# Optimization experiments

Measured on AMD Instinct MI355X. Metric: run time of the kernel, lower is better.

## Reference

```python
"""Two-layer interleaved hybrid decoder trunk (causal).

Layer 0: macaron half-step SwiGLU -> Griffin recurrent block (RG-LRU) -> macaron half-step SwiGLU.
Layer 1: macaron half-step SwiGLU -> LongNet-style mixture of dilated sliding-window attentions
         (QK-norm, shared T5 relative-position bias, groups merged by softmax denominators) -> half-step SwiGLU.
Input  x: (BATCH, SEQ, D_MODEL) float32.  Output: (BATCH, SEQ, D_MODEL).
"""
import math
import jax, jax.numpy as jnp
from jax import lax

D_MODEL = 1024
BATCH = 8
SEQ = 2048
DEPTH = 2

N_MIXERS = 2
N_A_LAYERS = (DEPTH + 1) // 2
N_B_LAYERS = DEPTH // 2
RMS_EPS = 1e-6

D_FF = 2816
FFN_RES = 0.5

D_RNN = 1280
N_RNN_BLOCKS = 10
RNN_BLOCK = D_RNN // N_RNN_BLOCKS
CONV_WIDTH = 4
LRU_C = 8.0

HEAD_DIM = 64
HEADS_PER_GROUP = D_MODEL // HEAD_DIM
DILATION_GROUPS = ((128, 1), (512, 4), (2048, 16))
N_GROUPS = len(DILATION_GROUPS)
N_ATT_HEADS = N_GROUPS * HEADS_PER_GROUP
QKV_WIDTH = 3 * N_ATT_HEADS * HEAD_DIM
ATT_OUT_WIDTH = HEADS_PER_GROUP * HEAD_DIM
N_BUCKETS = 32
MAX_DISTANCE = 2048


def rms_norm(x, g):
    xf = x.astype(jnp.float32)
    y = xf * lax.rsqrt(jnp.mean(xf * xf, axis=-1, keepdims=True) + RMS_EPS)
    return (y * g.astype(jnp.float32)).astype(x.dtype)


def swiglu(x, w_in, w_out):
    gate, up = jnp.split(x @ w_in, 2, axis=-1)
    return (jax.nn.silu(gate) * up) @ w_out


def rglru_mixer(x, w_in, conv_w, conv_b, w_a, b_a, w_x, b_x, lam, w_out):
    B, S, _ = x.shape
    gate, u = jnp.split(x @ w_in, 2, axis=-1)
    up = jnp.pad(u, ((0, 0), (CONV_WIDTH - 1, 0), (0, 0)))
    conv = conv_b
    for k in range(CONV_WIDTH):
        conv = conv + up[:, k:k + S] * conv_w[k]
    uf = conv.astype(jnp.float32)
    ub = uf.reshape(B, S, N_RNN_BLOCKS, RNN_BLOCK)
    r = jax.nn.sigmoid(jnp.einsum('bsnc,ncd->bsnd', ub, w_a.astype(jnp.float32)).reshape(B, S, D_RNN) + b_a.astype(jnp.float32))
    i = jax.nn.sigmoid(jnp.einsum('bsnc,ncd->bsnd', ub, w_x.astype(jnp.float32)).reshape(B, S, D_RNN) + b_x.astype(jnp.float32))
    log_a = -LRU_C * r * jax.nn.softplus(-lam.astype(jnp.float32))
    a = jnp.exp(log_a)
    b = jnp.sqrt(-jnp.expm1(2.0 * log_a)) * (i * uf)

    def combine(left, right):
        a1, b1 = left
        a2, b2 = right
        return a1 * a2, a2 * b1 + b2

    _, h = lax.associative_scan(combine, (a, b), axis=1)
    y = h.astype(x.dtype) * jax.nn.gelu(gate)
    return y @ w_out


def t5_causal_bucket(dist):
    max_exact = N_BUCKETS // 2
    n = jnp.maximum(dist, 0)
    nf = jnp.maximum(n, 1).astype(jnp.float32)
    large = max_exact + (jnp.log(nf / max_exact) / math.log(MAX_DISTANCE / max_exact) * (N_BUCKETS - max_exact)).astype(jnp.int32)
    large = jnp.minimum(large, N_BUCKETS - 1)
    return jnp.where(n < max_exact, n, large)


def dilated_group(q, k, v, bias_tbl, window, dilation):
    B, S, H, Dh = q.shape
    d = dilation
    blk = window // dilation
    span = d * blk
    Sp = ((S + span - 1) // span) * span
    pad = ((0, 0), (0, Sp - S), (0, 0), (0, 0))
    L = Sp // d
    nb = L // blk

    def to_sub(t):
        t = jnp.pad(t, pad).reshape(B, L, d, H, Dh).transpose(0, 2, 1, 3, 4)
        return t.reshape(B, d, nb, blk, H, Dh)

    def with_prev(t):
        prev = jnp.pad(t, ((0, 0), (0, 0), (1, 0), (0, 0), (0, 0), (0, 0)))[:, :, :-1]
        return jnp.concatenate([prev, t], axis=3)

    qs = to_sub(q).astype(jnp.float32)
    ks = with_prev(to_sub(k)).astype(jnp.float32)
    vs = with_prev(to_sub(v))
    scores = jnp.einsum('brnqhc,brnkhc->brnhqk', qs, ks) * (HEAD_DIM ** -0.5)

    qi = jnp.arange(blk)[:, None]
    kj = jnp.arange(2 * blk)[None, :]
    dist = qi - kj + blk
    band = (dist >= 0) & (dist <= blk)
    key_exists = (jnp.arange(nb)[:, None, None] > 0) | (kj[None] >= blk)
    mask = (band[None] & key_exists)[:, None]
    bias = bias_tbl.astype(jnp.float32)[t5_causal_bucket(dist * d)].transpose(2, 0, 1)
    scores = jnp.where(mask, scores + bias, -jnp.inf)
    lse = jax.nn.logsumexp(scores, axis=-1)
    p = jnp.exp(scores - lse[..., None])
    o = jnp.einsum('brnhqk,brnkhc->brnqhc', p, vs.astype(jnp.float32))
    o = o.reshape(B, d, L, H, Dh).transpose(0, 2, 1, 3, 4).reshape(B, Sp, H, Dh)[:, :S]
    lse = lse.transpose(0, 1, 2, 4, 3).reshape(B, d, L, H).transpose(0, 2, 1, 3).reshape(B, Sp, H)[:, :S]
    return o, lse


def dilated_attention(x, w_qkv, q_gain, k_gain, rel_bias, w_o):
    B, S, _ = x.shape
    qkv = (x @ w_qkv).reshape(B, S, 3, N_GROUPS, HEADS_PER_GROUP, HEAD_DIM)
    q = rms_norm(qkv[:, :, 0], q_gain)
    k = rms_norm(qkv[:, :, 1], k_gain)
    v = qkv[:, :, 2]
    outs, lses = [], []
    for g, (window, dilation) in enumerate(DILATION_GROUPS):
        tbl = rel_bias[:, g * HEADS_PER_GROUP:(g + 1) * HEADS_PER_GROUP]
        o, lse = dilated_group(q[:, :, g], k[:, :, g], v[:, :, g], tbl, window, dilation)
        outs.append(o)
        lses.append(lse)
    wts = jax.nn.softmax(jnp.stack(lses, axis=0), axis=0)
    o = jnp.einsum('gbsh,gbshc->bshc', wts, jnp.stack(outs, axis=0))
    return o.reshape(B, S, ATT_OUT_WIDTH).astype(x.dtype) @ w_o


def setup_inputs(seed: int = 0) -> dict:
    key = jax.random.key(seed)
    ks = jax.random.split(key, 24)
    nrm = jax.random.normal
    f32 = jnp.float32
    x = nrm(ks[0], (BATCH, SEQ, D_MODEL), f32)
    norm_g = 1.0 + 0.05 * nrm(ks[1], (DEPTH, 3, D_MODEL), f32)
    ffn_w_in = nrm(ks[2], (DEPTH, 2, D_MODEL, 2 * D_FF), f32) * D_MODEL ** -0.5
    ffn_w_out = nrm(ks[3], (DEPTH, 2, D_FF, D_MODEL), f32) * D_FF ** -0.5
    rnn_w_in = nrm(ks[4], (N_A_LAYERS, D_MODEL, 2 * D_RNN), f32) * D_MODEL ** -0.5
    rnn_conv_w = nrm(ks[5], (N_A_LAYERS, CONV_WIDTH, D_RNN), f32) * CONV_WIDTH ** -0.5
    rnn_conv_b = 0.02 * nrm(ks[6], (N_A_LAYERS, D_RNN), f32)
    rnn_w_a = nrm(ks[7], (N_A_LAYERS, N_RNN_BLOCKS, RNN_BLOCK, RNN_BLOCK), f32) * RNN_BLOCK ** -0.5
    rnn_b_a = 0.02 * nrm(ks[8], (N_A_LAYERS, D_RNN), f32)
    rnn_w_x = nrm(ks[9], (N_A_LAYERS, N_RNN_BLOCKS, RNN_BLOCK, RNN_BLOCK), f32) * RNN_BLOCK ** -0.5
    rnn_b_x = 0.02 * nrm(ks[10], (N_A_LAYERS, D_RNN), f32)
    a_c = jax.random.uniform(ks[11], (N_A_LAYERS, D_RNN), f32, 0.9, 0.999)
    a_base = a_c ** (1.0 / LRU_C)
    rnn_lambda = jnp.log(a_base) - jnp.log1p(-a_base)
    rnn_w_out = nrm(ks[12], (N_A_LAYERS, D_RNN, D_MODEL), f32) * D_RNN ** -0.5
    att_w_qkv = nrm(ks[13], (N_B_LAYERS, D_MODEL, QKV_WIDTH), f32) * D_MODEL ** -0.5
    att_q_gain = 1.0 + 0.05 * nrm(ks[14], (N_B_LAYERS, HEAD_DIM), f32)
    att_k_gain = 1.0 + 0.05 * nrm(ks[15], (N_B_LAYERS, HEAD_DIM), f32)
    att_w_o = nrm(ks[16], (N_B_LAYERS, ATT_OUT_WIDTH, D_MODEL), f32) * ATT_OUT_WIDTH ** -0.5
    rel_bias = 0.5 * nrm(ks[17], (N_BUCKETS, N_ATT_HEADS), f32)
    return {'x': x, 'norm_g': norm_g, 'ffn_w_in': ffn_w_in, 'ffn_w_out': ffn_w_out,
            'rnn_w_in': rnn_w_in, 'rnn_conv_w': rnn_conv_w, 'rnn_conv_b': rnn_conv_b,
            'rnn_w_a': rnn_w_a, 'rnn_b_a': rnn_b_a, 'rnn_w_x': rnn_w_x, 'rnn_b_x': rnn_b_x,
            'rnn_lambda': rnn_lambda, 'rnn_w_out': rnn_w_out,
            'att_w_qkv': att_w_qkv, 'att_q_gain': att_q_gain, 'att_k_gain': att_k_gain,
            'att_w_o': att_w_o, 'rel_bias': rel_bias}


def reference(x, norm_g, ffn_w_in, ffn_w_out, rnn_w_in, rnn_conv_w, rnn_conv_b,
              rnn_w_a, rnn_b_a, rnn_w_x, rnn_b_x, rnn_lambda, rnn_w_out,
              att_w_qkv, att_q_gain, att_k_gain, att_w_o, rel_bias):
    for layer in range(DEPTH):
        g = norm_g[layer]
        x = x + FFN_RES * swiglu(rms_norm(x, g[0]), ffn_w_in[layer, 0], ffn_w_out[layer, 0])
        h = rms_norm(x, g[1])
        j = layer // N_MIXERS
        if layer % N_MIXERS == 0:
            x = x + rglru_mixer(h, rnn_w_in[j], rnn_conv_w[j], rnn_conv_b[j], rnn_w_a[j], rnn_b_a[j],
                                rnn_w_x[j], rnn_b_x[j], rnn_lambda[j], rnn_w_out[j])
        else:
            x = x + dilated_attention(h, att_w_qkv[j], att_q_gain[j], att_k_gain[j], rel_bias, att_w_o[j])
        x = x + FFN_RES * swiglu(rms_norm(x, g[2]), ffn_w_in[layer, 1], ffn_w_out[layer, 1])
    return x
```

## Files before the change

kernel.hip:

```cpp
#include <hip/hip_runtime.h>
#include <cstdio>
#include <cstdint>

#ifndef SINGLE_LAUNCH
#define SINGLE_LAUNCH 1
#define DUP_MASK 0u
#define DUP_N 1
#define DUP_EXTRA_BARRIERS 0
#define DUP_SKIP_EPI 0
#endif

namespace pg8 {
#define PG8_LAS __attribute__((address_space(3)))
typedef unsigned short bf16_t;
typedef short bf16x8 __attribute__((ext_vector_type(8)));
typedef float f32x4 __attribute__((ext_vector_type(4)));
typedef unsigned u32x4 __attribute__((ext_vector_type(4)));
constexpr int BM = 256, BK = 64, HALF = 128, HTB = HALF * BK * 2, STAGE_BYTES = 8 * HTB, NXCD = 8, WGM = 8;

__host__ __device__ __forceinline__ int lds_byte(int r, int c) { return (r >> 3) * 1024 + (r & 7) * 128 + ((((c >> 3) ^ (r & 7)) & 7) << 4) + (c & 7) * 2; }
__host__ __device__ __forceinline__ void stage_rc(int b, int& R, int& C) { const int sidx = b / 1024, w = b % 1024, rowin = w / 128, pch = (w % 128) / 16; R = sidx * 8 + rowin; C = ((pch ^ rowin) & 7) * 8; }
__host__ __device__ __forceinline__ int perm32(int rho) { const int n = rho >> 4, i = rho & 15; return 8 * (i >> 2) + 4 * n + (i & 3); }

struct Unit { int pm, pn; };
struct Gemm { const bf16_t* A; const bf16_t* Bt; int M, N, K; };

struct StaticOrder {
    int nM, nN, nwg, G, c;
    __host__ __device__ void init(int M, int N, int G_, int c_) { nM = M / BM; nN = N / BM; nwg = nM * nN; G = G_; c = c_; }
    __host__ __device__ bool next(int i, Unit& u) const {
        const long L = (long)i * G + c; if (L >= nwg) return false;
        int wgid = (int)L; { const int q = nwg / NXCD, r = nwg % NXCD, xcd = wgid % NXCD, off = wgid / NXCD; wgid = (xcd < r ? xcd * (q + 1) : r * (q + 1) + (xcd - r) * q) + off; }
        const int nig = WGM * nN, gid = wgid / nig, fm = gid * WGM, gsz = (nM - fm) < WGM ? (nM - fm) : WGM;
        u.pm = fm + ((wgid % nig) % gsz); u.pn = (wgid % nig) / gsz; return true;
    }
    __device__ __forceinline__ void a_ready(const Unit&) const {}
    __device__ __forceinline__ void done(const Unit&) const {}
};

__device__ __forceinline__ unsigned cvt_pk_bf16(float lo, float hi) { unsigned r; asm volatile("v_cvt_pk_bf16_f32 %0, %1, %2" : "=v"(r) : "v"(lo), "v"(hi)); return r; }

template <class Epi, class Sched, bool ALIGN_EPI = false, bool SP2 = false>
__device__ __forceinline__ void gemm_phase(PG8_LAS unsigned char* lds, const Gemm g, const Sched& S, const Epi& E) {
    int tid_ = threadIdx.x; asm volatile("" : "+v"(tid_));
    const int tid = tid_, wid = __builtin_amdgcn_readfirstlane(tid >> 6), lane = tid & 63, wr = wid >> 2, wc = wid & 3, fr = lane & 15, fq = lane >> 4;
    const int K = g.K, nt = K / BK;
    unsigned voffA, voffB;
    { int R, C; stage_rc(tid * 16, R, C); const int Rb = Epi::PERM ? ((R & ~31) + perm32(R & 31)) : R; voffA = (unsigned)(R * K + C) * 2u; voffB = (unsigned)(Rb * K + C) * 2u; }
    const size_t pstep = (size_t)64 * K * 2;
    const size_t kstep = (size_t)(BK * 2);
    const size_t hstep = (size_t)HALF * K * 2;
    const size_t tstep = 2 * hstep;
    const unsigned ldsw = (unsigned)wid * 1024u;
    const int aoff = lds_byte(wr * 64 + fr, fq * 8), boff = lds_byte(wc * 32 + fr, fq * 8);
#define PG8_SA(b, h) (((b) * 2 + (h)) * HTB)
#define PG8_SB(b, h) ((4 + (b) * 2 + (h)) * HTB)
#define PG8_STAGE(bufoff, gbase, voff) do { _Pragma("unroll") for (int _i = 0; _i < 2; ++_i) \
        __builtin_amdgcn_global_load_lds((const unsigned*)((const char*)(gbase) + _i * pstep + (voff)), (PG8_LAS unsigned*)(lds + (bufoff) + ldsw + _i * 8192), 16, 0, 0); } while (0)
#define PG8_LDA(dst, b, h) do { _Pragma("unroll") for (int m = 0; m < 4; ++m) _Pragma("unroll") for (int k = 0; k < 2; ++k) dst[m][k] = *(const PG8_LAS bf16x8*)(lds + PG8_SA(b, h) + (aoff ^ (k * 64)) + m * 2048); } while (0)
#define PG8_LDB(dst, b, h) do { _Pragma("unroll") for (int n = 0; n < 2; ++n) _Pragma("unroll") for (int k = 0; k < 2; ++k) dst[n][k] = *(const PG8_LAS bf16x8*)(lds + PG8_SB(b, h) + (boff ^ (k * 64)) + n * 2048); } while (0)
#define PG8_MMA(ai, bj, At, Bt) do { __builtin_amdgcn_s_setprio(1); _Pragma("unroll") for (int m = 0; m < 4; ++m) _Pragma("unroll") for (int n = 0; n < 2; ++n) _Pragma("unroll") for (int k = 0; k < 2; ++k) \
        acc[ai][bj][m][n] = __builtin_amdgcn_mfma_f32_16x16x32_bf16(Bt[n][k], At[m][k], acc[ai][bj][m][n], 0, 0, 0); __builtin_amdgcn_s_setprio(0); } while (0)
#define PG8_WAIT_V(n) asm volatile("s_waitcnt vmcnt(" #n ")" ::: "memory")
#define PG8_WAIT_L(n) asm volatile("s_waitcnt lgkmcnt(" #n ")" ::: "memory")
#define PG8_BAR __builtin_amdgcn_s_barrier()
#define PG8_SCHED __builtin_amdgcn_sched_barrier(0)
    Unit cur, nxt; int ui = 0;
    if (!S.next(0, cur)) return;
    f32x4 acc[2][2][4][2];
#pragma unroll
    for (int a = 0; a < 2; ++a)
#pragma unroll
        for (int b = 0; b < 2; ++b)
#pragma unroll
            for (int m = 0; m < 4; ++m)
#pragma unroll
                for (int n = 0; n < 2; ++n) acc[a][b][m][n] = (f32x4){0.f, 0.f, 0.f, 0.f};
    bf16x8 At[4][2], B0[2][2], B1[2][2];
    const char* cA = (const char*)g.A + (size_t)cur.pm * tstep; const char* cB = (const char*)g.Bt + (size_t)cur.pn * tstep;
    S.a_ready(cur);
    if constexpr (SP2) {
        PG8_STAGE(PG8_SB(0, 0), cB, voffB); PG8_STAGE(PG8_SB(0, 1), cB + hstep, voffB); PG8_STAGE(PG8_SA(0, 0), cA, voffA); PG8_STAGE(PG8_SA(0, 1), cA + hstep, voffA);
        if (wr == 1) PG8_BAR;
        PG8_WAIT_V(2); PG8_BAR;
        PG8_STAGE(PG8_SB(1, 0), cB + kstep, voffB); PG8_STAGE(PG8_SA(1, 0), cA + kstep, voffA); PG8_STAGE(PG8_SB(1, 1), cB + hstep + kstep, voffB);
        PG8_WAIT_V(6); PG8_BAR;
    } else {
        PG8_STAGE(PG8_SB(0, 0), cB, voffB); PG8_STAGE(PG8_SA(0, 0), cA, voffA); PG8_STAGE(PG8_SB(0, 1), cB + hstep, voffB); PG8_STAGE(PG8_SA(0, 1), cA + hstep, voffA);
        if (wr == 1) PG8_BAR;
        PG8_WAIT_V(4); PG8_BAR;
        PG8_STAGE(PG8_SB(1, 0), cB + kstep, voffB); PG8_STAGE(PG8_SA(1, 0), cA + kstep, voffA); PG8_STAGE(PG8_SB(1, 1), cB + hstep + kstep, voffB);
        PG8_WAIT_V(6); PG8_BAR;
    }
    for (;;) {
        const bool has_next = S.next(ui + 1, nxt);
        const char* nA = has_next ? (const char*)g.A + (size_t)nxt.pm * tstep : cA; const char* nB = has_next ? (const char*)g.Bt + (size_t)nxt.pn * tstep : cB;
        for (int t = 0; t < nt; t += 2) {
            const bool last = (t == nt - 2);
            const char* a1 = cA + (size_t)(t + 1) * kstep;
            const char* a2 = last ? nA : cA + (size_t)(t + 2) * kstep; const char* b2 = last ? nB : cB + (size_t)(t + 2) * kstep;
            const char* a3 = a2 + kstep; const char* b3 = b2 + kstep;
            if (last && has_next) S.a_ready(nxt);
            if constexpr (SP2) {
            PG8_LDB(B0, 0, 0); PG8_LDB(B1, 0, 1); PG8_SCHED; PG8_LDA(At, 0, 0); PG8_STAGE(PG8_SA(1, 1), a1 + hstep, voffA);
            PG8_WAIT_V(8); PG8_WAIT_L(0); PG8_BAR; PG8_MMA(0, 0, At, B0); PG8_MMA(0, 1, At, B1); PG8_BAR; PG8_SCHED;
            PG8_LDA(At, 0, 1); PG8_STAGE(PG8_SB(0, 0), b2, voffB); PG8_STAGE(PG8_SB(0, 1), b2 + hstep, voffB); PG8_STAGE(PG8_SA(0, 0), a2, voffA);
            PG8_WAIT_V(8); PG8_WAIT_L(0); PG8_BAR; PG8_MMA(1, 0, At, B0); PG8_MMA(1, 1, At, B1); PG8_BAR; PG8_SCHED;
            PG8_LDB(B0, 1, 0); PG8_LDB(B1, 1, 1); PG8_SCHED; PG8_LDA(At, 1, 0); PG8_STAGE(PG8_SA(0, 1), a2 + hstep, voffA);
            PG8_WAIT_V(8); PG8_WAIT_L(0); PG8_BAR; PG8_MMA(0, 0, At, B0); PG8_MMA(0, 1, At, B1); PG8_BAR; PG8_SCHED;
            PG8_LDA(At, 1, 1); PG8_STAGE(PG8_SB(1, 0), b3, voffB); PG8_STAGE(PG8_SB(1, 1), b3 + hstep, voffB); PG8_STAGE(PG8_SA(1, 0), a3, voffA);
            PG8_WAIT_V(8); PG8_WAIT_L(0); PG8_BAR; PG8_MMA(1, 0, At, B0); PG8_MMA(1, 1, At, B1); PG8_BAR; PG8_SCHED;
            } else {
            PG8_LDB(B0, 0, 0); PG8_SCHED; PG8_LDA(At, 0, 0); PG8_STAGE(PG8_SA(1, 1), a1 + hstep, voffA);
            PG8_WAIT_L(8); PG8_BAR; PG8_WAIT_L(0); PG8_MMA(0, 0, At, B0); PG8_BAR; PG8_SCHED;
            PG8_LDB(B1, 0, 1); PG8_STAGE(PG8_SB(0, 0), b2, voffB);
            PG8_BAR; PG8_WAIT_L(0); PG8_MMA(0, 1, At, B1); PG8_BAR;
            PG8_LDA(At, 0, 1); PG8_STAGE(PG8_SA(0, 0), a2, voffA);
            PG8_BAR; PG8_WAIT_L(0); PG8_MMA(1, 0, At, B0); PG8_BAR; PG8_SCHED;
            PG8_STAGE(PG8_SB(0, 1), b2 + hstep, voffB);
            PG8_WAIT_V(6); PG8_BAR; PG8_MMA(1, 1, At, B1); PG8_BAR;
            PG8_LDB(B0, 1, 0); PG8_SCHED; PG8_LDA(At, 1, 0); PG8_STAGE(PG8_SA(0, 1), a2 + hstep, voffA);
            PG8_WAIT_L(8); PG8_BAR; PG8_WAIT_L(0); PG8_MMA(0, 0, At, B0); PG8_BAR; PG8_SCHED;
            PG8_LDB(B1, 1, 1); PG8_STAGE(PG8_SB(1, 0), b3, voffB);
            PG8_BAR; PG8_WAIT_L(0); PG8_MMA(0, 1, At, B1); PG8_BAR;
            PG8_LDA(At, 1, 1); PG8_STAGE(PG8_SA(1, 0), a3, voffA);
            PG8_BAR; PG8_WAIT_L(0); PG8_MMA(1, 0, At, B0); PG8_BAR; PG8_SCHED;
            PG8_STAGE(PG8_SB(1, 1), b3 + hstep, voffB);
            PG8_WAIT_V(6); PG8_BAR; PG8_MMA(1, 1, At, B1); PG8_BAR;
            }
        }
        if constexpr (ALIGN_EPI) { if (wr == 0) PG8_BAR; }
        E(acc, cur, ui, wr, wc, fr, fq); S.done(cur);
        if (!has_next) break;
#pragma unroll
        for (int a = 0; a < 2; ++a)
#pragma unroll
            for (int b = 0; b < 2; ++b)
#pragma unroll
                for (int m = 0; m < 4; ++m)
#pragma unroll
                    for (int n = 0; n < 2; ++n) acc[a][b][m][n] = (f32x4){0.f, 0.f, 0.f, 0.f};
        cur = nxt; cA = nA; cB = nB; ++ui;
        if constexpr (ALIGN_EPI) { if (wr == 1) PG8_BAR; }
    }
    PG8_WAIT_V(0);
    if constexpr (!ALIGN_EPI) { if (wr == 0) PG8_BAR; }
    PG8_BAR;
#undef PG8_SA
#undef PG8_SB
#undef PG8_STAGE
#undef PG8_LDA
#undef PG8_LDB
#undef PG8_MMA
#undef PG8_WAIT_V
#undef PG8_WAIT_L
#undef PG8_BAR
#undef PG8_SCHED
}
}

constexpr int BATCH = 8, SEQ = 2048, D = 1024, M = BATCH * SEQ;
constexpr int FF = 2816, DRNN = 1280, NBLK = 10, RBLK = 128, CONVW = 4;
constexpr int NHEAD = 16, HD = 64, NGRP = 3, NQKV = 9216;
constexpr float RMS_EPS = 1e-6f;
constexpr float LOG2E = 1.4426950408889634f;
constexpr int NWAVES = 8;

typedef unsigned short bf16;
typedef unsigned v4u __attribute__((ext_vector_type(4)));
typedef unsigned v2u __attribute__((ext_vector_type(2)));
typedef float f32x4 __attribute__((ext_vector_type(4)));
#define GAS __attribute__((address_space(1)))
#define LAS __attribute__((address_space(3)))
typedef GAS unsigned gu32;
#define RLX_AGENT __ATOMIC_RELAXED, __HIP_MEMORY_SCOPE_AGENT
#define LDS_WAIT() asm volatile("s_waitcnt lgkmcnt(0)" ::: "memory")

#ifndef RESID_BF16
#define RESID_BF16 1
#endif
constexpr size_t MiB = 1u << 20;
constexpr size_t WS_CTL = 0, CTL_ZERO_BYTES = 1 * MiB;
constexpr size_t WS_SSQ = 1 * MiB;
constexpr size_t WS_BIAS = 2 * MiB;
constexpr size_t WS_XB = 3 * MiB;
constexpr size_t WS_WO = 35 * MiB;
constexpr size_t WS_WQKV = 37 * MiB;
constexpr size_t WS_QKV = 55 * MiB;
constexpr size_t QKV_SLAB = (size_t)M * 1024 * 2;
constexpr size_t WS_LSE = 343 * MiB;
constexpr size_t WS_END = 352 * MiB;
constexpr size_t WS_WIN0 = 55 * MiB, WS_WOUT0 = 66 * MiB, WS_WIN1 = 72 * MiB, WS_WOUT1 = 83 * MiB, WS_WIN2 = 89 * MiB, WS_WOUT2 = 100 * MiB;
constexpr size_t WS_WRIN = 106 * MiB, WS_WROUT = 111 * MiB, WS_WA = 114 * MiB, WS_WX = 114 * MiB + 512 * 1024;
constexpr size_t WS_ACT = 115 * MiB;
constexpr size_t WS_G = 203 * MiB, WS_U = 243 * MiB, WS_Y = 283 * MiB;
constexpr size_t WS_ATT = WS_QKV + 3 * QKV_SLAB;
constexpr size_t WS_WOUT3 = 346 * MiB;
constexpr size_t WS_ACT3 = WS_QKV;
static_assert(WS_Y + (size_t)M * DRNN * 2 <= WS_LSE && WS_ACT + (size_t)M * FF * 2 <= WS_G && WS_WX + 327680 <= WS_ACT, "ws map");
static_assert(WS_QKV + 9 * QKV_SLAB == WS_LSE && WS_LSE + (size_t)3 * M * 16 * 4 <= WS_WOUT3 && WS_WOUT3 + (size_t)D * FF * 2 <= WS_END && RESID_BF16 == 1, "ws map");
constexpr int CW_BAR = 4096;

constexpr int RING_BYTES = 131072;
constexpr int RSTD_OFF = RING_BYTES + 1024, RSTD_MAX_UNITS = 9, GAIN_OFF = RSTD_OFF + RSTD_MAX_UNITS * 256 * 4;
constexpr int LDS_BYTES = 147456;
constexpr int MISC_OFF = LDS_BYTES - 128;
static_assert(GAIN_OFF + 512 <= LDS_BYTES - 128, "LDS map");

#define XB_TMO      128
#define XB_XCNT(j)  (256  + 64 * (j))
#define XB_XSUB(j)  (1280 + 64 * (j))
#define XB_XGEN(j)  (2304 + 64 * (j))
#define XB_TOP      3328
#define XB_TOPGEN   3392
#define XCD_BAR_WORDS 3456
#define XB_SPIN_CAP (1u << 18)
__device__ __forceinline__ unsigned xb_ld(unsigned* p)              { return __hip_atomic_load(p, __ATOMIC_RELAXED, __HIP_MEMORY_SCOPE_AGENT); }
__device__ __forceinline__ unsigned xb_add(unsigned* p, unsigned v) { return __hip_atomic_fetch_add(p, v, __ATOMIC_RELAXED, __HIP_MEMORY_SCOPE_AGENT); }
__device__ __forceinline__ unsigned xb_xcc_id() { return (unsigned)__builtin_amdgcn_s_getreg((3 << 11) | 20) & 0xFu; }
#define XB_SPIN(cond, bar) do { unsigned _sp = 0; while (cond) { __builtin_amdgcn_s_sleep(1); \
    if ((++_sp & 255u) == 0u) { if (xb_ld(&(bar)[XB_TMO])) break; if (_sp > XB_SPIN_CAP) { atomicAdd(&(bar)[XB_TMO], 1u); break; } } } } while (0)
struct XcdBarrier { unsigned* bar; unsigned x; volatile LAS unsigned* st; };
__device__ __forceinline__ XcdBarrier xcd_barrier_post(unsigned* bar, volatile LAS unsigned* st) {
    XcdBarrier b; b.bar = bar; b.x = xb_xcc_id(); b.st = st;
    if (threadIdx.x == 0) (void)xb_add(&bar[XB_XCNT(b.x)], 1u);
    return b;
}
__device__ __forceinline__ void xcd_barrier_complete(unsigned* bar, unsigned x, unsigned& nloc, unsigned& nx) {
    const unsigned G = gridDim.x * gridDim.y * gridDim.z;
    unsigned sum, cnt, mine, sp = 0u;
    for (;;) {
        sum = 0u; cnt = 0u; mine = 0u;
#pragma unroll
        for (unsigned j = 0; j < 16; ++j) { const unsigned c = xb_ld(&bar[XB_XCNT(j)]); sum += c; cnt += (c > 0u) ? 1u : 0u; mine = (j == x) ? c : mine; }
        if (sum == G) break;
        __builtin_amdgcn_s_sleep(1);
        if ((++sp & 255u) == 0u) { if (xb_ld(&bar[XB_TMO])) break; if (sp > XB_SPIN_CAP) { atomicAdd(&bar[XB_TMO], 1u); break; } }
    }
    nloc = mine > 0u ? mine : 1u; nx = cnt > 0u ? cnt : 1u;
}
__device__ __forceinline__ void xcd_barrier(const XcdBarrier& b) {
    asm volatile("s_waitcnt vmcnt(0)" ::: "memory");
    __syncthreads();
    if (threadIdx.x == 0) {
        unsigned* bar = b.bar;
        __builtin_amdgcn_s_waitcnt(0);
        unsigned nloc = b.st[0], nx = b.st[1];
        if (nloc == 0u) { xcd_barrier_complete(bar, b.x, nloc, nx); b.st[0] = nloc; b.st[1] = nx; }
        const unsigned old = xb_add(&bar[XB_XSUB(b.x)], 1u);
        const unsigned gen = old / nloc;
        if (old + 1u == (gen + 1u) * nloc) {
            __builtin_amdgcn_fence(__ATOMIC_RELEASE, "agent");
            asm volatile("s_waitcnt vmcnt(0)" ::: "memory");
            const unsigned og = xb_add(&bar[XB_TOP], 1u);
            const unsigned tg = og / nx;
            if (og + 1u == (tg + 1u) * nx) xb_add(&bar[XB_TOPGEN], 1u);
            else XB_SPIN(xb_ld(&bar[XB_TOPGEN]) == tg, bar);
            __builtin_amdgcn_fence(__ATOMIC_ACQUIRE, "agent");
            xb_add(&bar[XB_XGEN(b.x)], 1u);
            asm volatile("s_waitcnt vmcnt(0)" ::: "memory");
        } else {
            XB_SPIN(xb_ld(&bar[XB_XGEN(b.x)]) == gen, bar);
            __builtin_amdgcn_fence(__ATOMIC_ACQUIRE, "agent");
            asm volatile("s_waitcnt vmcnt(0)" ::: "memory");
        }
    }
    __syncthreads();
}

__device__ __forceinline__ unsigned f2bf(float f) { unsigned u = __builtin_bit_cast(unsigned, f); return (u + 0x7fffu + ((u >> 16) & 1u)) >> 16; }
__device__ __forceinline__ unsigned pk2(float lo, float hi) { return f2bf(lo) | (f2bf(hi) << 16); }
__device__ __forceinline__ float bf_lo(unsigned w) { return __builtin_bit_cast(float, w << 16); }
__device__ __forceinline__ float bf_hi(unsigned w) { return __builtin_bit_cast(float, w & 0xffff0000u); }
__device__ __forceinline__ float bf2f(bf16 v) { return __builtin_bit_cast(float, (unsigned)v << 16); }
__device__ __forceinline__ float wave_sum(float v) {
#pragma unroll
    for (int o = 1; o < 64; o <<= 1) v += __shfl_xor(v, o);
    return v;
}
__device__ __forceinline__ float fast_sigmoid(float x) { return __builtin_amdgcn_rcpf(1.f + __builtin_amdgcn_exp2f(-LOG2E * x)); }
__device__ __forceinline__ float row_rstd(const float* ssq, int row) {
    const f32x4* p = (const f32x4*)(ssq + (size_t)row * 16); const f32x4 a = p[0], b = p[1], c = p[2], d = p[3];
    const float s = ((a.x + a.y) + (a.z + a.w)) + ((b.x + b.y) + (b.z + b.w)) + ((c.x + c.y) + (c.z + c.w)) + ((d.x + d.y) + (d.z + d.w));
    return rsqrtf(s * (1.0f / D) + RMS_EPS);
}

typedef float f32x2 __attribute__((ext_vector_type(2)));
template <class Sched> __device__ __forceinline__ void fill_rstd(LAS unsigned char* lds, const Sched& S, const float* ssq, int tid) {
    LAS float* rt = (LAS float*)(lds + RSTD_OFF); pg8::Unit u;
    for (int i = 0; i < RSTD_MAX_UNITS && S.next(i, u); ++i)
        if ((tid >> 8) == (i & 1)) { const int r = tid & 255; rt[i * 256 + r] = row_rstd(ssq, u.pm * 256 + r); }
    __syncthreads();
}
using pg8::Unit;
__device__ __forceinline__ f32x2 silu_mul_pk(f32x2 g, f32x2 up) {
    const f32x2 t = g * (-LOG2E); f32x2 e; e.x = __builtin_amdgcn_exp2f(t.x); e.y = __builtin_amdgcn_exp2f(t.y);
    const f32x2 d = e + 1.0f; f32x2 r; r.x = __builtin_amdgcn_rcpf(d.x); r.y = __builtin_amdgcn_rcpf(d.y);
    return (g * r) * up;
}
struct EpiSwiGLU {
    static constexpr bool PERM = true;
    const LAS float* rtab; bf16* act; int skip;
    __device__ __forceinline__ void operator()(const f32x4 (&acc)[2][2][4][2], const Unit& u, int ui, int wr, int wc, int fr, int fq) const {
        if (skip == 1) return;
#pragma unroll
        for (int ai = 0; ai < 2; ++ai)
#pragma unroll
            for (int m = 0; m < 4; ++m) {
                const int rl = ai * 128 + wr * 64 + m * 16 + fr, row = u.pm * 256 + rl;
                const float rs = rtab[ui * 256 + rl];
                f32x2 v[4];
#pragma unroll
                for (int n = 0; n < 2; ++n)
#pragma unroll
                    for (int e = 0; e < 2; ++e) { const f32x2 g = (f32x2){acc[ai][0][m][n][2 * e], acc[ai][0][m][n][2 * e + 1]} * rs, up = (f32x2){acc[ai][1][m][n][2 * e], acc[ai][1][m][n][2 * e + 1]} * rs;
                        v[n * 2 + e] = silu_mul_pk(g, up); }
                v4u w; w.x = pg8::cvt_pk_bf16(v[0].x, v[0].y); w.y = pg8::cvt_pk_bf16(v[1].x, v[1].y); w.z = pg8::cvt_pk_bf16(v[2].x, v[2].y); w.w = pg8::cvt_pk_bf16(v[3].x, v[3].y);
                if (skip != 2 || w.x == 0x7fc17fc1u) *(v4u*)(act + (size_t)row * FF + u.pn * 128 + wc * 32 + 8 * fq) = w;
            }
    }
};
#ifndef RESID_BF16
#define RESID_BF16 1
#endif
struct EpiRes {
    static constexpr bool PERM = true;
    const float* xin; float* xout; bf16* xb; float* ssq; float scale; bool skip;
    __device__ __forceinline__ void operator()(const f32x4 (&acc)[2][2][4][2], const Unit& u, int ui, int wr, int wc, int fr, int fq) const {
        if (skip) return;
        if (xin) run<true>(acc, u, wr, wc, fr, fq); else run<false>(acc, u, wr, wc, fr, fq);
    }
    template <bool F32IN> __device__ __forceinline__ void run(const f32x4 (&acc)[2][2][4][2], const Unit& u, int wr, int wc, int fr, int fq) const {
#pragma unroll
        for (int ai = 0; ai < 2; ++ai) {
            f32x4 xv[4][2][2];
#pragma unroll
            for (int m = 0; m < 4; ++m)
#pragma unroll
                for (int bj = 0; bj < 2; ++bj) { const size_t off = (size_t)(u.pm * 256 + ai * 128 + wr * 64 + m * 16 + fr) * D + u.pn * 256 + bj * 128 + wc * 32 + 8 * fq;
                    if (F32IN) { xv[m][bj][0] = *(const f32x4*)(xin + off); xv[m][bj][1] = *(const f32x4*)(xin + off + 4); }
                    else { const v4u w = *(const v4u*)(xb + off); xv[m][bj][0] = (f32x4){bf_lo(w.x), bf_hi(w.x), bf_lo(w.y), bf_hi(w.y)}; xv[m][bj][1] = (f32x4){bf_lo(w.z), bf_hi(w.z), bf_lo(w.w), bf_hi(w.w)}; } }
#pragma unroll
            for (int m = 0; m < 4; ++m) {
                const int row = u.pm * 256 + ai * 128 + wr * 64 + m * 16 + fr;
                float ss = 0.f;
#pragma unroll
                for (int bj = 0; bj < 2; ++bj) {
                    const size_t off = (size_t)row * D + u.pn * 256 + bj * 128 + wc * 32 + 8 * fq;
                    const f32x4 y0 = xv[m][bj][0] + acc[ai][bj][m][0] * scale, y1 = xv[m][bj][1] + acc[ai][bj][m][1] * scale;
                    if (xout) { *(f32x4*)(xout + off) = y0; *(f32x4*)(xout + off + 4) = y1; }
                    v4u w; w.x = pg8::cvt_pk_bf16(y0[0], y0[1]); w.y = pg8::cvt_pk_bf16(y0[2], y0[3]); w.z = pg8::cvt_pk_bf16(y1[0], y1[1]); w.w = pg8::cvt_pk_bf16(y1[2], y1[3]);
                    *(v4u*)(xb + off) = w;
                    ss += (y0[0] * y0[0] + y0[1] * y0[1]) + (y0[2] * y0[2] + y0[3] * y0[3]) + (y1[0] * y1[0] + y1[1] * y1[1]) + (y1[2] * y1[2] + y1[3] * y1[3]);
                }
                ss += __shfl_xor(ss, 16); ss += __shfl_xor(ss, 32);
                if (fq == 0) ssq[(size_t)row * 16 + u.pn * 4 + wc] = ss;
            }
            asm volatile("" ::: "memory");
        }
    }
};
struct EpiRnnIn {
    static constexpr bool PERM = true;
    const LAS float* rtab; bf16* Gb; bf16* Ub;
    template <bool GATE> __device__ __forceinline__ void run(const f32x4 (&acc)[2][2][4][2], const Unit& u, int ui, int wr, int wc, int fr, int fq, bf16* dstb, int pc) const {
#pragma unroll
        for (int ai = 0; ai < 2; ++ai)
#pragma unroll
            for (int m = 0; m < 4; ++m) {
                const int rl = ai * 128 + wr * 64 + m * 16 + fr, row = u.pm * 256 + rl;
                const float rs = rtab[ui * 256 + rl];
#pragma unroll
                for (int bj = 0; bj < 2; ++bj) {
                    f32x2 v[4];
#pragma unroll
                    for (int n = 0; n < 2; ++n)
#pragma unroll
                        for (int e = 0; e < 2; ++e) { f32x2 x = (f32x2){acc[ai][bj][m][n][2 * e], acc[ai][bj][m][n][2 * e + 1]} * rs;
                            if (GATE) {
                                const f32x2 t = (x * x * 0.044715f + 1.0f) * x * (-1.5957691216057308f * LOG2E); f32x2 ex; ex.x = __builtin_amdgcn_exp2f(t.x); ex.y = __builtin_amdgcn_exp2f(t.y);
                                const f32x2 d = ex + 1.0f; f32x2 r; r.x = __builtin_amdgcn_rcpf(d.x); r.y = __builtin_amdgcn_rcpf(d.y); x = x * r; }
                            v[n * 2 + e] = x; }
                    v4u w; w.x = pg8::cvt_pk_bf16(v[0].x, v[0].y); w.y = pg8::cvt_pk_bf16(v[1].x, v[1].y); w.z = pg8::cvt_pk_bf16(v[2].x, v[2].y); w.w = pg8::cvt_pk_bf16(v[3].x, v[3].y);
                    *(v4u*)(dstb + (size_t)row * DRNN + pc * 256 + bj * 128 + wc * 32 + 8 * fq) = w;
                }
            }
    }
    __device__ __forceinline__ void operator()(const f32x4 (&acc)[2][2][4][2], const Unit& u, int ui, int wr, int wc, int fr, int fq) const {
        if (u.pn < 5) run<true>(acc, u, ui, wr, wc, fr, fq, Gb, u.pn); else run<false>(acc, u, ui, wr, wc, fr, fq, Ub, u.pn - 5);
    }
};
struct EpiQKV {
    static constexpr bool PERM = true;
    const LAS float* rtab; const LAS float* gtab; bf16* qkv; bool skip;
    __device__ __forceinline__ void operator()(const f32x4 (&acc)[2][2][4][2], const Unit& u, int ui, int wr, int wc, int fr, int fq) const {
        if (skip) return;
        const int hs = u.pn * 4 + wc, kind = hs / 48, gh = hs - kind * 48, g = gh >> 4, h = gh & 15, l2d = 2 * g;
        bf16* slab = qkv + (size_t)(kind * 3 + g) * ((size_t)M * 1024);
        f32x4 gv[2][2];
#pragma unroll
        for (int bj = 0; bj < 2; ++bj)
#pragma unroll
            for (int n = 0; n < 2; ++n) { gv[bj][n] = (f32x4){1.f, 1.f, 1.f, 1.f}; if (kind < 2) gv[bj][n] = *(const LAS f32x4*)(gtab + kind * 64 + 32 * bj + 8 * fq + 4 * n); }
#pragma unroll
        for (int ai = 0; ai < 2; ++ai)
#pragma unroll
            for (int m = 0; m < 4; ++m) {
                const int rl = ai * 128 + wr * 64 + m * 16 + fr, row = u.pm * 256 + rl;
                const float rs = rtab[ui * 256 + rl];
                f32x4 v[2][2]; float ss = 0.f;
#pragma unroll
                for (int bj = 0; bj < 2; ++bj)
#pragma unroll
                    for (int n = 0; n < 2; ++n) { v[bj][n] = acc[ai][bj][m][n] * rs; const f32x4 t = v[bj][n] * v[bj][n]; ss += (t[0] + t[1]) + (t[2] + t[3]); }
                float rn = 1.f;
                if (kind < 2) { ss += __shfl_xor(ss, 16); ss += __shfl_xor(ss, 32); rn = rsqrtf(ss * (1.0f / HD) + RMS_EPS); }
                const int b = row >> 11, t = row & 2047, rres = t & ((1 << l2d) - 1), l = t >> l2d, L = 2048 >> l2d;
                bf16* dst = slab + ((size_t)(b * 16 + h) * 2048 + rres * L + l) * 64 + 8 * fq;
#pragma unroll
                for (int bj = 0; bj < 2; ++bj) {
                    const f32x4 a0 = v[bj][0] * gv[bj][0] * rn, a1 = v[bj][1] * gv[bj][1] * rn;
                    v4u w; w.x = pg8::cvt_pk_bf16(a0[0], a0[1]); w.y = pg8::cvt_pk_bf16(a0[2], a0[3]); w.z = pg8::cvt_pk_bf16(a1[0], a1[1]); w.w = pg8::cvt_pk_bf16(a1[2], a1[3]);
                    *(v4u*)(dst + 32 * bj) = w;
                }
            }
    }
};

struct Args { const float* in[18]; float* out; unsigned char* ws; int ph_lo, ph_hi; };
enum { I_X = 0, I_NORMG, I_FFN_WIN, I_FFN_WOUT, I_RNN_WIN, I_CONV_W, I_CONV_B, I_WA, I_BA, I_WX, I_BX, I_LAM, I_RNN_WOUT, I_WQKV, I_QGAIN, I_KGAIN, I_WO, I_RELB };

struct Ctx { LAS unsigned char* lds; int tid, lane, wave, G, vcu; unsigned char* ws; };

typedef short v4i16_t __attribute__((ext_vector_type(4)));
__device__ __forceinline__ v4i16_t vtr16(const LAS unsigned char* p) { return __builtin_amdgcn_ds_read_tr16_b64_v4i16((LAS v4i16_t*)p); }
enum { CM_NONE = 0, CM_FFN = 1, CM_QKV = 2 };
__device__ __forceinline__ int colmap(int mode, int vr) {
    if (mode == CM_FFN) { const int pn = vr >> 8, w = vr & 255; return (w >> 7) * FF + 128 * pn + (w & 127); }
    if (mode == CM_QKV) { const int pn = vr >> 8, w = vr & 255, bj = w >> 7, wc = (w >> 5) & 3, j = w & 31; return 256 * pn + 64 * wc + 32 * bj + j; }
    return vr;
}
__device__ __forceinline__ void transpose_item(const float* W, int K, int N, const float* gvec, bf16* WT, int mode, LAS unsigned char* scr, int item, int lane) {
    const int nblk = N / 64, kb = item / nblk, nb = item - kb * nblk, k0 = 64 * kb, vr0 = 64 * nb;
    const int col4 = lane & 15, rsub = lane >> 4, nsrc = colmap(mode, vr0 + 32 * (col4 >> 3)) + (col4 & 7) * 4;
    const float* src = W + (size_t)(k0 + rsub) * N + nsrc;
    f32x4 w[16];
#pragma unroll
    for (int i = 0; i < 16; ++i) w[i] = __builtin_nontemporal_load((const GAS f32x4*)(src + (size_t)(4 * i) * N));
    if (gvec) {
#pragma unroll
        for (int i = 0; i < 16; ++i) w[i] = w[i] * gvec[k0 + 4 * i + rsub];
    }
#pragma unroll
    for (int i = 0; i < 16; ++i) { v2u p; p.x = pg8::cvt_pk_bf16(w[i][0], w[i][1]); p.y = pg8::cvt_pk_bf16(w[i][2], w[i][3]);
        *(LAS v2u*)(scr + (col4 >> 3) * 4096 + (4 * i + rsub) * 64 + (col4 & 7) * 8) = p; }
    const int q = (lane & 15) >> 2, p4 = lane & 3, gidx = lane >> 4;
#pragma unroll
    for (int r = 0; r < 8; ++r) { const int nb16 = r >> 1, kh = r & 1, kbase = 32 * kh + 8 * gidx;
        const LAS unsigned char* a = scr + (nb16 >> 1) * 4096 + (kbase + q) * 64 + ((nb16 & 1) * 16 + 4 * p4) * 2;
        const v4i16_t lo = vtr16(a), hi = vtr16(a + 4 * 64);
        v4u o; { const v2u l2 = __builtin_bit_cast(v2u, lo), h2 = __builtin_bit_cast(v2u, hi); o.x = l2.x; o.y = l2.y; o.z = h2.x; o.w = h2.y; }
        *(GAS v4u*)(WT + (size_t)(vr0 + nb16 * 16 + (lane & 15)) * K + k0 + kbase) = o; }
}
struct MatJob { const float* W; int K, N; const float* g; bf16* WT; int mode; };
__device__ __forceinline__ MatJob mat_job(const Ctx& C, const Args& a, int idx) {
    unsigned char* ws = C.ws; const float* ng = a.in[I_NORMG]; MatJob j;
    switch (idx) {
    case 0: j = MatJob{a.in[I_FFN_WIN] + (size_t)0 * D * 2 * FF, D, 2 * FF, ng + 0 * D, (bf16*)(ws + WS_WIN0), CM_FFN}; break;
    case 1: j = MatJob{a.in[I_FFN_WOUT] + (size_t)0 * FF * D, FF, D, nullptr, (bf16*)(ws + WS_WOUT0), CM_NONE}; break;
    case 2: j = MatJob{a.in[I_RNN_WIN], D, 2 * DRNN, ng + 1 * D, (bf16*)(ws + WS_WRIN), CM_NONE}; break;
    case 3: j = MatJob{a.in[I_RNN_WOUT], DRNN, D, nullptr, (bf16*)(ws + WS_WROUT), CM_NONE}; break;
    case 4: j = MatJob{a.in[I_FFN_WIN] + (size_t)1 * D * 2 * FF, D, 2 * FF, ng + 2 * D, (bf16*)(ws + WS_WIN1), CM_FFN}; break;
    case 5: j = MatJob{a.in[I_FFN_WOUT] + (size_t)1 * FF * D, FF, D, nullptr, (bf16*)(ws + WS_WOUT1), CM_NONE}; break;
    case 6: j = MatJob{a.in[I_WO], D, D, nullptr, (bf16*)(ws + WS_WO), CM_NONE}; break;
    case 7: j = MatJob{a.in[I_WQKV], D, NQKV, ng + 4 * D, (bf16*)(ws + WS_WQKV), CM_QKV}; break;
    case 8: j = MatJob{a.in[I_FFN_WIN] + (size_t)2 * D * 2 * FF, D, 2 * FF, ng + 3 * D, (bf16*)(ws + WS_WIN2), CM_FFN}; break;
    case 9: j = MatJob{a.in[I_FFN_WOUT] + (size_t)2 * FF * D, FF, D, nullptr, (bf16*)(ws + WS_WOUT2), CM_NONE}; break;
    case 10: j = MatJob{a.in[I_FFN_WIN] + (size_t)3 * D * 2 * FF, D, 2 * FF, ng + 5 * D, (bf16*)a.out, CM_FFN}; break;
    default: j = MatJob{a.in[I_FFN_WOUT] + (size_t)3 * FF * D, FF, D, nullptr, (bf16*)(ws + WS_WOUT3), CM_NONE}; break;
    }
    return j;
}
__device__ __forceinline__ void convert_mats(const Ctx& C, const Args& a, int first, int last, int gw, int NGW) {
    LAS unsigned char* scr = C.lds + C.wave * 8192;
    int base = 0;
    for (int mi = first; mi < last; ++mi) {
        const MatJob j = mat_job(C, a, mi); const int cnt = (j.K / 64) * (j.N / 64);
        int it = (gw - base) % NGW; if (it < 0) it += NGW;
        for (; it < cnt; it += NGW) transpose_item(j.W, j.K, j.N, j.g, j.WT, j.mode, scr, it, C.lane);
        base += cnt;
    }
}
__device__ __forceinline__ void spare_convert(const Ctx& C, const Args& a, int first, int last, int nwg) {
    const int R = (nwg + C.G - 1) / C.G, first_spare = nwg - (R - 1) * C.G, nspare = C.G - first_spare, c = (int)blockIdx.x;
    if (nspare > 0) { if (c >= first_spare) convert_mats(C, a, first, last, (c - first_spare) * NWAVES + C.wave, nspare * NWAVES); }
    else convert_mats(C, a, first, last, c * NWAVES + C.wave, C.G * NWAVES);
    __syncthreads();
}
__device__ __forceinline__ int t5_bucket(int n) {
    if (n < 16) return n;
    int b = 16;
    b += (n >= 22) + (n >= 30) + (n >= 40) + (n >= 54) + (n >= 73) + (n >= 99) + (n >= 134) + (n >= 182) + (n >= 246) + (n >= 332) + (n >= 450) + (n >= 609) + (n >= 825) + (n >= 1117) + (n >= 1513);
    return b;
}
__device__ __forceinline__ void p_prologue(const Ctx& C, const Args& a) {
    const int gw = C.vcu * NWAVES + C.wave, NGW = C.G * NWAVES;
    convert_mats(C, a, 0, 1, gw, NGW);
    {   LAS unsigned char* scr = C.lds + C.wave * 8192;
        for (int it = gw; it < 2 * NBLK * 4; it += NGW) { const int which = it / (NBLK * 4), r = it % (NBLK * 4), blk = r >> 2, sub = r & 3;
            const float* W = (which ? a.in[I_WX] : a.in[I_WA]) + (size_t)blk * RBLK * RBLK; bf16* WT = (bf16*)(C.ws + (which ? WS_WX : WS_WA)) + (size_t)blk * RBLK * RBLK;
            transpose_item(W, RBLK, RBLK, nullptr, WT, CM_NONE, scr, sub, C.lane); } }
    const float* x = a.in[I_X]; bf16* xb = (bf16*)(C.ws + WS_XB); float* ssq = (float*)(C.ws + WS_SSQ);
    for (int m = gw; m < M; m += NGW) {
        const GAS f32x4* xr = (const GAS f32x4*)(x + (size_t)m * D) + C.lane; f32x4 v[4]; float s = 0.f;
#pragma unroll
        for (int j = 0; j < 4; ++j) { v[j] = __builtin_nontemporal_load(xr + 64 * j); s += (v[j].x * v[j].x + v[j].y * v[j].y) + (v[j].z * v[j].z + v[j].w * v[j].w); }
        s = wave_sum(s);
        GAS v2u* o8 = (GAS v2u*)(xb + (size_t)m * D) + C.lane;
#pragma unroll
        for (int j = 0; j < 4; ++j) { v2u w; w.x = pk2(v[j].x, v[j].y); w.y = pk2(v[j].z, v[j].w); o8[64 * j] = w; }
        if (C.lane < 16) ssq[(size_t)m * 16 + C.lane] = (C.lane == 0) ? s : 0.f;
    }
    float* bt = (float*)(C.ws + WS_BIAS); const float* rb = a.in[I_RELB];
    for (int i = blockIdx.x * 512 + C.tid; i < 48 * 129; i += C.G * 512) { const int gh = i / 129, dist = i - gh * 129, g = gh >> 4;
        bt[gh * 132 + dist] = rb[t5_bucket(dist << (2 * g)) * 48 + gh] * LOG2E; }
}

typedef float f32x16 __attribute__((ext_vector_type(16)));
typedef short bf16x8v __attribute__((ext_vector_type(8)));
constexpr int RM_WB = 0, RM_WB_GATE = 64 * 272, RM_CW = 36864, RM_CMP = RM_CW + 2560, RM_TILE = 49152, RM_TILE_BYTES = 36 * 256, RM_END = RM_TILE + 8 * RM_TILE_BYTES;
static_assert(RM_WB + 2 * RM_WB_GATE <= RM_CW && RM_CMP + 2 * 2 * 8 * 64 * 4 <= RM_TILE && RM_END <= RING_BYTES, "rnn-mid LDS map");
__device__ __forceinline__ bf16x8v pack8(const float (&v)[8]) {
    v4u w; w.x = pg8::cvt_pk_bf16(v[0], v[1]); w.y = pg8::cvt_pk_bf16(v[2], v[3]); w.z = pg8::cvt_pk_bf16(v[4], v[5]); w.w = pg8::cvt_pk_bf16(v[6], v[7]);
    return __builtin_bit_cast(bf16x8v, w);
}
__device__ __forceinline__ void p_rnn_mid(const Ctx& C, const Args& a) {
    const bf16* U = (const bf16*)(C.ws + WS_U); const bf16* Gb = (const bf16*)(C.ws + WS_G); bf16* Y = (bf16*)(C.ws + WS_Y);
    const bf16* WAb = (const bf16*)(C.ws + WS_WA); const bf16* WXb = (const bf16*)(C.ws + WS_WX);
    LAS unsigned char* L = C.lds;
    LAS float* CW = (LAS float*)(L + RM_CW); LAS float* CMP = (LAS float*)(L + RM_CMP);
    const int wave = C.wave;
    LAS unsigned char* wt = L + RM_TILE + wave * RM_TILE_BYTES;
    for (int item = blockIdx.x; item < BATCH * NBLK * 2; item += C.G) {
        const int b = item / (NBLK * 2), n = (item % (NBLK * 2)) >> 1, half = item & 1;
        int tid = C.tid; asm volatile("" : "+v"(tid));
        const int lane = tid & 63, r32 = lane & 31, hh = lane >> 5;
        __syncthreads();
#pragma unroll
        for (int p = 0; p < 4; ++p) { const int idx = p * 512 + tid, gate = idx >> 10, rem = idx & 1023, row = rem >> 4, c16 = rem & 15;
            const v4u w = *(const v4u*)((gate ? WXb : WAb) + (size_t)(n * 128 + 64 * half + row) * 128 + c16 * 8);
            *(LAS v4u*)(L + RM_WB + gate * RM_WB_GATE + row * 272 + c16 * 16) = w; }
        CW[tid] = a.in[I_CONV_W][(tid >> 7) * DRNN + n * 128 + (tid & 127)];
        if (tid < 128) CW[512 + tid] = a.in[I_CONV_B][n * 128 + tid];
        __syncthreads();
        float ba[2], bx[2], spl[2], Ht[2];
#pragma unroll
        for (int cb = 0; cb < 2; ++cb) { const int ch = n * 128 + 64 * half + 32 * cb + r32; ba[cb] = a.in[I_BA][ch]; bx[cb] = a.in[I_BX][ch];
            spl[cb] = -8.0f * LOG2E * log1pf(expf(-a.in[I_LAM][ch])); Ht[cb] = 0.f; }
        bf16x8v idf[2];
#pragma unroll
        for (int sp = 0; sp < 2; ++sp)
#pragma unroll
            for (int j = 0; j < 8; ++j) idf[sp][j] = (16 * sp + 8 * hh + j == r32) ? (short)0x3F80 : (short)0;
        const int urow = lane >> 4, uch = lane & 15, grow = lane >> 3, gch = lane & 7;
        v4u uraw[9], graw[4];
#define RM_LOADU(TILE) do { const int tp_ = (TILE) * 256 + wave * 32; const int ub_ = (b * SEQ + tp_ - 3 + urow) * DRNN + n * 128 + uch * 8;        \
        _Pragma("unroll") for (int i_ = 0; i_ < 9; ++i_) uraw[i_] = *(const v4u*)(U + (ptrdiff_t)(ub_ + i_ * 4 * DRNN)); \
        if (tp_ == 0 && urow < 3) uraw[0] = (v4u){0u, 0u, 0u, 0u};         } while (0)
#define RM_LOADG(TILE) do { const int gb_ = (b * SEQ + (TILE) * 256 + wave * 32 + grow) * DRNN + n * 128 + 64 * half + gch * 8; \
        _Pragma("unroll") for (int i_ = 0; i_ < 4; ++i_) graw[i_] = *(const v4u*)(Gb + (unsigned)(gb_ + i_ * 8 * DRNN)); } while (0)
        RM_LOADU(0);
        for (int tile = 0; tile < 8; ++tile) {
            const int tposw = tile * 256 + wave * 32;
            const size_t tok0 = (size_t)b * SEQ + tposw;
            LAS float* CWt = CW; LAS unsigned char* WBt = L + RM_WB; asm volatile("" : "+v"(CWt), "+v"(WBt));
            RM_LOADG(tile);
#pragma unroll
            for (int i = 0; i < 9; ++i) { const int rl = 4 * i + urow; *(LAS v4u*)(wt + rl * 256 + ((uch ^ (rl & 15)) << 4)) = uraw[i]; }
            {
                const int tg = lane >> 4, cc = lane & 15;
                f32x2 wv[4][4], bv2[4];
#pragma unroll
                for (int k = 0; k < 4; ++k) { const f32x4 w0 = *(const LAS f32x4*)(CWt + k * 128 + 8 * cc), w1 = *(const LAS f32x4*)(CWt + k * 128 + 8 * cc + 4);
                    wv[k][0] = (f32x2){w0[0], w0[1]}; wv[k][1] = (f32x2){w0[2], w0[3]}; wv[k][2] = (f32x2){w1[0], w1[1]}; wv[k][3] = (f32x2){w1[2], w1[3]}; }
                { const f32x4 b0 = *(const LAS f32x4*)(CWt + 512 + 8 * cc), b1 = *(const LAS f32x4*)(CWt + 512 + 8 * cc + 4);
                  bv2[0] = (f32x2){b0[0], b0[1]}; bv2[1] = (f32x2){b0[2], b0[3]}; bv2[2] = (f32x2){b1[0], b1[1]}; bv2[3] = (f32x2){b1[2], b1[3]}; }
                v4u ur[11];
#pragma unroll
                for (int j = 0; j < 11; ++j) { const int rl = 8 * tg + j; ur[j] = *(const LAS v4u*)(wt + rl * 256 + ((cc ^ (rl & 15)) << 4)); }
                f32x2 o[8][4];
#pragma unroll
                for (int i = 0; i < 8; ++i)
#pragma unroll
                    for (int e = 0; e < 4; ++e) o[i][e] = bv2[e];
#pragma unroll
                for (int j = 0; j < 11; ++j) {
                    const f32x2 u0 = (f32x2){bf_lo(ur[j].x), bf_hi(ur[j].x)}, u1 = (f32x2){bf_lo(ur[j].y), bf_hi(ur[j].y)}, u2 = (f32x2){bf_lo(ur[j].z), bf_hi(ur[j].z)}, u3 = (f32x2){bf_lo(ur[j].w), bf_hi(ur[j].w)};
#pragma unroll
                    for (int k = 0; k < 4; ++k) { const int i = j - k; if (i >= 0 && i < 8) {
                        o[i][0] += wv[k][0] * u0; o[i][1] += wv[k][1] * u1; o[i][2] += wv[k][2] * u2; o[i][3] += wv[k][3] * u3; } }
                }
#pragma unroll
                for (int i = 0; i < 8; ++i) { const int rl = 8 * tg + i;
                    v4u w; w.x = pg8::cvt_pk_bf16(o[i][0].x, o[i][0].y); w.y = pg8::cvt_pk_bf16(o[i][1].x, o[i][1].y); w.z = pg8::cvt_pk_bf16(o[i][2].x, o[i][2].y); w.w = pg8::cvt_pk_bf16(o[i][3].x, o[i][3].y);
                    *(LAS v4u*)(wt + rl * 256 + ((cc ^ (rl & 15)) << 4)) = w; }
            }
            bf16x8v af[8];
#pragma unroll
            for (int s = 0; s < 8; ++s) af[s] = *(const LAS bf16x8v*)(wt + r32 * 256 + (((2 * s + hh) ^ (r32 & 15)) << 4));
#pragma unroll
            for (int i = 0; i < 4; ++i) *(LAS v4u*)(wt + (8 * i + grow) * 128 + gch * 16) = graw[i];
            f32x16 acc[2][2], ufa[2];
#pragma unroll
            for (int cb = 0; cb < 2; ++cb)
#pragma unroll
                for (int e = 0; e < 16; ++e) { acc[0][cb][e] = 0.f; acc[1][cb][e] = 0.f; ufa[cb][e] = 0.f; }
            bf16x8v bq[2][4];
#define RM_LDB(S, DST) do { _Pragma("unroll") for (int g_ = 0; g_ < 2; ++g_) _Pragma("unroll") for (int c_ = 0; c_ < 2; ++c_) \
                DST[g_ * 2 + c_] = *(const LAS bf16x8v*)(WBt + g_ * RM_WB_GATE + (32 * c_ + r32) * 272 + (16 * (S) + 8 * hh) * 2); } while (0)
            RM_LDB(0, bq[0]);
#pragma unroll
            for (int s = 0; s < 8; ++s) {
                if (s < 7) RM_LDB(s + 1, bq[(s + 1) & 1]);
#pragma unroll
                for (int gt = 0; gt < 2; ++gt)
#pragma unroll
                    for (int cb = 0; cb < 2; ++cb) acc[gt][cb] = __builtin_amdgcn_mfma_f32_32x32x16_bf16(af[s], bq[s & 1][gt * 2 + cb], acc[gt][cb], 0, 0, 0);
            }
#undef RM_LDB
#pragma unroll
            for (int cb = 0; cb < 2; ++cb)
#pragma unroll
                for (int sp = 0; sp < 2; ++sp) { const bf16x8v asel = half ? af[4 + 2 * cb + sp] : af[2 * cb + sp];
                    ufa[cb] = __builtin_amdgcn_mfma_f32_32x32x16_bf16(asel, idf[sp], ufa[cb], 0, 0, 0); }
#pragma unroll
            for (int cb = 0; cb < 2; ++cb)
#pragma unroll
                for (int e = 0; e < 16; ++e) {
                    const float uf = ufa[cb][e];
                    const float r = fast_sigmoid(acc[0][cb][e] + ba[cb]), ii = fast_sigmoid(acc[1][cb][e] + bx[cb]);
                    const float av = __builtin_amdgcn_exp2f(r * spl[cb]);
                    const float bv = __builtin_amdgcn_sqrtf(fmaxf(1.f - av * av, 0.f)) * (ii * uf);
                    acc[0][cb][e] = av; acc[1][cb][e] = bv;
                }
            float A0[2][4], B0[2][4], A1[2][4], B1[2][4];
            const int par = tile & 1;
#pragma unroll
            for (int cb = 0; cb < 2; ++cb) {
                float Aw = 1.f, Bw = 0.f;
#pragma unroll
                for (int q = 0; q < 4; ++q) {
                    const float a0 = acc[0][cb][4 * q], a1 = acc[0][cb][4 * q + 1], a2 = acc[0][cb][4 * q + 2], a3 = acc[0][cb][4 * q + 3];
                    const float Ag = (a0 * a1) * (a2 * a3);
                    const float Bg = ((acc[1][cb][4 * q] * a1 + acc[1][cb][4 * q + 1]) * a2 + acc[1][cb][4 * q + 2]) * a3 + acc[1][cb][4 * q + 3];
                    const float pA = __shfl_xor(Ag, 32), pB = __shfl_xor(Bg, 32);
                    A0[cb][q] = hh ? pA : Ag; B0[cb][q] = hh ? pB : Bg; A1[cb][q] = hh ? Ag : pA; B1[cb][q] = hh ? Bg : pB;
                    Bw = Bw * A0[cb][q] + B0[cb][q]; Aw *= A0[cb][q]; Bw = Bw * A1[cb][q] + B1[cb][q]; Aw *= A1[cb][q];
                }
                if (hh == 0) { CMP[((par * 2 + 0) * 8 + wave) * 64 + 32 * cb + r32] = Aw; CMP[((par * 2 + 1) * 8 + wave) * 64 + 32 * cb + r32] = Bw; }
            }
            __syncthreads();
            if (tile < 7) RM_LOADU(tile + 1);
#pragma unroll
            for (int cb = 0; cb < 2; ++cb) {
                float h = Ht[cb], hin = 0.f;
#pragma unroll
                for (int v = 0; v < 8; ++v) { const float Av = CMP[((par * 2 + 0) * 8 + v) * 64 + 32 * cb + r32], Bv = CMP[((par * 2 + 1) * 8 + v) * 64 + 32 * cb + r32];
                    hin = (v == wave) ? h : hin; h = Av * h + Bv; }
                Ht[cb] = h;
                float hc = hin;
#pragma unroll
                for (int q = 0; q < 4; ++q) {
                    const float c0 = hc; hc = A0[cb][q] * hc + B0[cb][q]; const float c1 = hc; hc = A1[cb][q] * hc + B1[cb][q];
                    float hv = hh ? c1 : c0;
#pragma unroll
                    for (int i = 0; i < 4; ++i) { const int e = 4 * q + i; hv = acc[0][cb][e] * hv + acc[1][cb][e];
                        const int tl = (e & 3) + 8 * (e >> 2) + 4 * hh;
                        LAS bf16* gp = (LAS bf16*)(wt + tl * 128 + (32 * cb + r32) * 2);
                        *gp = (bf16)f2bf(hv * bf2f(*gp)); }
                }
            }
#pragma unroll
            for (int i = 0; i < 4; ++i) { const v4u w = *(const LAS v4u*)(wt + (8 * i + grow) * 128 + gch * 16);
                *(v4u*)(Y + (unsigned)(((int)tok0 + 8 * i + grow) * DRNN + n * 128 + 64 * half + gch * 8)) = w; }
        }
#undef RM_LOADU
#undef RM_LOADG
    }
    const int nitems = BATCH * NBLK * 2;
    if (C.G > nitems) { if ((int)blockIdx.x >= nitems) convert_mats(C, a, 4, 7, ((int)blockIdx.x - nitems) * NWAVES + wave, (C.G - nitems) * NWAVES); }
    else { __syncthreads(); convert_mats(C, a, 4, 7, (int)blockIdx.x * NWAVES + wave, C.G * NWAVES); }
}
struct AttnUnit { const bf16* qrows; const bf16* kres; const bf16* vres; int l0, kb_lo, eoff; };
__device__ __forceinline__ AttnUnit attn_unit(const bf16* QKV, int g, int bh, int llin0) {
    AttnUnit u; const size_t SLAB = (size_t)M * 1024; const int L = SEQ >> (2 * g);
    u.l0 = llin0 & (L - 1); u.kb_lo = (u.l0 - 128) > 0 ? (u.l0 - 128) : 0; u.eoff = g * 192;
    u.qrows = QKV + (size_t)g * SLAB + ((size_t)bh * SEQ + llin0) * HD;
    u.kres = u.qrows + 3 * SLAB - (size_t)u.l0 * HD; u.vres = u.qrows + 6 * SLAB - (size_t)u.l0 * HD;
    return u;
}
typedef __bf16 bf16x2n __attribute__((ext_vector_type(2)));
__device__ __forceinline__ unsigned cvtpk_n(float lo, float hi) { const f32x2 v = {lo, hi}; return __builtin_bit_cast(unsigned, __builtin_convertvector(v, bf16x2n)); }
constexpr int AT_VT = 0, AT_EXT = 8 * 8192, AT_LACC = AT_EXT + 3 * 192 * 4, AT_OACC = AT_EXT + 4608;
static_assert(AT_LACC + 512 * 4 <= AT_OACC && AT_OACC + 512 * 128 <= MISC_OFF, "attention LDS map");
#define AT_QBLOCK(QF, O0, O1, MROW, LSUM, EB) do { \
        f32x16 p_; _Pragma("unroll") for (int e = 0; e < 16; ++e) p_[e] = 0.f; \
        _Pragma("unroll") for (int s_ = 0; s_ < 4; ++s_) p_ = __builtin_amdgcn_mfma_f32_32x32x16_bf16(kf[s_], QF[s_], p_, 0, 0, 0); \
        float bm_ = -1e30f; \
        _Pragma("unroll") for (int e = 0; e < 16; ++e) { p_[e] += ext[(EB) - ((e & 3) + 8 * (e >> 2))]; bm_ = fmaxf(bm_, p_[e]); } \
        bm_ = fmaxf(bm_, __shfl_xor(bm_, 32)); \
        const float mn_ = fmaxf(MROW, bm_), alpha_ = __builtin_amdgcn_exp2f(MROW - mn_); MROW = mn_; \
        float ps_ = 0.f; \
        _Pragma("unroll") for (int e = 0; e < 16; ++e) { p_[e] = __builtin_amdgcn_exp2f(p_[e] - mn_); ps_ += p_[e]; } \
        LSUM = LSUM * alpha_ + ps_; \
        _Pragma("unroll") for (int e = 0; e < 16; ++e) { O0[e] *= alpha_; O1[e] *= alpha_; } \
        _Pragma("unroll") for (int s_ = 0; s_ < 2; ++s_) { \
            v4u w_; w_.x = cvtpk_n(p_[8 * s_], p_[8 * s_ + 1]); w_.y = cvtpk_n(p_[8 * s_ + 2], p_[8 * s_ + 3]); w_.z = cvtpk_n(p_[8 * s_ + 4], p_[8 * s_ + 5]); w_.w = cvtpk_n(p_[8 * s_ + 6], p_[8 * s_ + 7]); \
            const bf16x8v pf_ = __builtin_bit_cast(bf16x8v, w_); \
            const v4i16_t a00_ = vtr16(vt + (16 * s_) * 64 + vtr_off), a01_ = vtr16(vt + (16 * s_ + 8) * 64 + vtr_off), a10_ = vtr16(vt + 2048 + (16 * s_) * 64 + vtr_off), a11_ = vtr16(vt + 2048 + (16 * s_ + 8) * 64 + vtr_off); \
            O0 = __builtin_amdgcn_mfma_f32_32x32x16_bf16((bf16x8v){a00_[0], a00_[1], a00_[2], a00_[3], a01_[0], a01_[1], a01_[2], a01_[3]}, pf_, O0, 0, 0, 0); \
            O1 = __builtin_amdgcn_mfma_f32_32x32x16_bf16((bf16x8v){a10_[0], a10_[1], a10_[2], a10_[3], a11_[0], a11_[1], a11_[2], a11_[3]}, pf_, O1, 0, 0, 0); } \
    } while (0)
#define AT_COMBINE(MODE, O0, O1, MROW, LSUM, TL) do { \
        const float ltot_ = LSUM + __shfl_xor(LSUM, 32), inv_ = 1.f / ltot_, lse_ = MROW + log2f(ltot_); const int tl_ = (TL); \
        LAS unsigned char* orow_ = C.lds + AT_OACC + tl_ * 128; LAS float* lacc_ = (LAS float*)(C.lds + AT_LACC); \
        float wo_ = 0.f, wn_ = inv_; \
        if (MODE != 0) { const float lo_ = lacc_[tl_], mx_ = fmaxf(lo_, lse_), eo_ = __builtin_amdgcn_exp2f(lo_ - mx_), en_ = __builtin_amdgcn_exp2f(lse_ - mx_), rs_ = 1.f / (eo_ + en_); \
            wo_ = eo_ * rs_; wn_ = en_ * rs_ * inv_; if (MODE == 1 && hh == 0) lacc_[tl_] = mx_ + log2f(eo_ + en_); } \
        else if (hh == 0) lacc_[tl_] = lse_; \
        _Pragma("unroll") for (int q = 0; q < 4; ++q) { \
            LAS v2u* p0_ = (LAS v2u*)(orow_ + ((q ^ (tl_ & 7)) << 4) + 8 * hh); LAS v2u* p1_ = (LAS v2u*)(orow_ + (((4 + q) ^ (tl_ & 7)) << 4) + 8 * hh); \
            float a_[8] = {O0[4 * q] * wn_, O0[4 * q + 1] * wn_, O0[4 * q + 2] * wn_, O0[4 * q + 3] * wn_, O1[4 * q] * wn_, O1[4 * q + 1] * wn_, O1[4 * q + 2] * wn_, O1[4 * q + 3] * wn_}; \
            if (MODE != 0) { const v2u c0_ = *p0_, c1_ = *p1_; \
                a_[0] += wo_ * bf_lo(c0_.x); a_[1] += wo_ * bf_hi(c0_.x); a_[2] += wo_ * bf_lo(c0_.y); a_[3] += wo_ * bf_hi(c0_.y); \
                a_[4] += wo_ * bf_lo(c1_.x); a_[5] += wo_ * bf_hi(c1_.x); a_[6] += wo_ * bf_lo(c1_.y); a_[7] += wo_ * bf_hi(c1_.y); } \
            v2u w0_, w1_; w0_.x = cvtpk_n(a_[0], a_[1]); w0_.y = cvtpk_n(a_[2], a_[3]); w1_.x = cvtpk_n(a_[4], a_[5]); w1_.y = cvtpk_n(a_[6], a_[7]); \
            if (MODE != 2) { *p0_ = w0_; *p1_ = w1_; } \
            else { bf16* g_ = ATT + (size_t)(row0 + tl_) * 1024 + h * 64 + 8 * q + 4 * hh; *(v2u*)g_ = w0_; *(v2u*)(g_ + 32) = w1_; } } \
    } while (0)
__device__ __forceinline__ void p_attn(const Ctx& C, bf16* ATT) {
    const bf16* QKV = (const bf16*)(C.ws + WS_QKV); const float* bt = (const float*)(C.ws + WS_BIAS);
    LAS float* ext = (LAS float*)(C.lds + AT_EXT);
    LAS unsigned char* vt = C.lds + AT_VT + C.wave * 8192; LAS unsigned char* kt = vt + 4096;
    const int wave = C.wave;
    v4u kfn[4], vvn[4];
#define AT_LOADKV(U, KB) do { const bf16* kblk_ = (U).kres + (size_t)(KB) * HD; const bf16* vblk_ = (U).vres + (size_t)(KB) * HD; \
        _Pragma("unroll") for (int i_ = 0; i_ < 4; ++i_) { vvn[i_] = *(const v4u*)(vblk_ + (8 * i_ + crow8) * HD + cch * 8); kfn[i_] = *(const v4u*)(kblk_ + (8 * i_ + crow8) * HD + cch * 8); } } while (0)
#define AT_TILE2FRAG(RAW, OFS, FR) do { _Pragma("unroll") for (int i_ = 0; i_ < 4; ++i_) *(LAS v4u*)(kt + (8 * i_ + crow8) * 128 + ((cch ^ crow8) << 4)) = RAW[(OFS) + i_]; \
        _Pragma("unroll") for (int s_ = 0; s_ < 4; ++s_) FR[s_] = *(const LAS bf16x8v*)(kt + r32 * 128 + (((2 * s_ + hh) ^ (r32 & 7)) << 4)); } while (0)
#define AT_LOADQFRAG(U, ROW0, FR) do { v4u q_[4]; _Pragma("unroll") for (int i_ = 0; i_ < 4; ++i_) q_[i_] = *(const v4u*)((U).qrows + ((ROW0) + 8 * i_ + crow8) * HD + cch * 8); AT_TILE2FRAG(q_, 0, FR); } while (0)
#define AT_STEP(KB, USEA, USEB) do { const int kb_ = (KB); \
            v4u vv[4], kraw[4]; bf16x8v kf[4]; \
            _Pragma("unroll") for (int i = 0; i < 4; ++i) { vv[i] = vvn[i]; kraw[i] = kfn[i]; } \
            if (kb_ - 32 >= cu.kb_lo) { AT_LOADKV(cu, kb_ - 32); } else if (has_next) { AT_LOADKV(nu, nu.l0); AT_LOADQ(nu); } \
            _Pragma("unroll") for (int i = 0; i < 4; ++i) *(LAS v4u*)(vt + (cch >> 2) * 2048 + (8 * i + crow8) * 64 + (cch & 3) * 16) = vv[i]; \
            AT_TILE2FRAG(kraw, 0, kf); \
            const int ebA = cu.eoff + cu.l0 + r32 - kb_ - 4 * hh + 32;            \
            if (USEA) { AT_QBLOCK(qfA, oA0, oA1, mA, lA, ebA); } \
        } while (0)
#define AT_ZERO(O0, O1, MR, LS) do { _Pragma("unroll") for (int e = 0; e < 16; ++e) { O0[e] = 0.f; O1[e] = 0.f; } MR = -1e30f; LS = 0.f; } while (0)
#define AT_DESC(V, STEP, U) do { const int v_ = (V), st_ = (STEP), bh_ = (v_ >> 1) & 127, sx_ = ((v_ & 1) << 1) | (v_ >> 8), s_ = (sx_ == 0) ? 0 : (sx_ == 1) ? 3 : (sx_ == 2) ? 1 : 2, g_ = st_ >> 1, j_ = st_ & 1; \
        const int ll_ = (g_ == 0) ? 512 * s_ + 64 * wave + 32 * j_ : (g_ == 1) ? (wave >> 1) * 512 + 128 * s_ + 64 * (wave & 1) + 32 * j_ : (2 * wave + j_) * 128 + 32 * s_; \
        U = attn_unit(QKV, g_, bh_, ll_); } while (0)
#define AT_LOADQ(U) do { _Pragma("unroll") for (int i_ = 0; i_ < 4; ++i_) qraw[i_] = *(const v4u*)((U).qrows + (8 * i_ + crow8) * HD + cch * 8); } while (0)
    const int total = BATCH * NHEAD * 4;
    if ((int)blockIdx.x >= total) return;
    AttnUnit nu; v4u qraw[4];
    {   const int lane = C.lane, crow8 = lane >> 3, cch = lane & 7;
        AT_DESC(blockIdx.x, 0, nu); AT_LOADKV(nu, nu.l0); AT_LOADQ(nu); }
    for (int v = blockIdx.x; v < total; v += C.G) {
        int tid = C.tid; asm volatile("" : "+v"(tid));
        const int lane = tid & 63, r32 = lane & 31, hh = lane >> 5;
        const int crow8 = lane >> 3, cch = lane & 7;
        const int vtr_off = (4 * hh + ((lane & 15) >> 2)) * 64 + ((lane >> 4) & 1) * 32 + (lane & 3) * 8;
        const int bh = (v >> 1) & 127, sidx = ((v & 1) << 1) | (v >> 8), s = (sidx == 0) ? 0 : (sidx == 1) ? 3 : (sidx == 2) ? 1 : 2, h = bh & 15;
        const int row0 = (bh >> 4) * SEQ + 512 * s;
        __syncthreads();
        for (int i = tid; i < 3 * 192; i += 512) { const int g = i / 192, dist = i - g * 192 - 32; ext[i] = (dist >= 0 && dist <= 128) ? bt[(g * 16 + h) * 132 + dist] : -1e30f; }
        __syncthreads();
        f32x16 oA0, oA1; float mA, lA; bf16x8v qfA[4];
#pragma unroll 1
        for (int step = 0; step < 6; ++step) {
            const int g = step >> 1, j = step & 1;
            const int tl = (g == 0) ? 64 * wave + 32 * j + r32 : (g == 1) ? 256 * (wave & 1) + (wave >> 1) + 4 * (32 * j + r32) : 16 * r32 + 2 * wave + j;
            const AttnUnit cu = nu;
            const bool has_next = (step < 5) || (v + C.G < total);
            if (has_next) { if (step < 5) AT_DESC(v, step + 1, nu); else AT_DESC(v + C.G, 0, nu); }
            AT_TILE2FRAG(qraw, 0, qfA);
            AT_ZERO(oA0, oA1, mA, lA);
            for (int kb = cu.l0; kb >= cu.kb_lo; kb -= 32) AT_STEP(kb, true, false);
            AT_COMBINE(g, oA0, oA1, mA, lA, tl);
            if (j == 1 && g < 2) __syncthreads();
        }
    }
#undef AT_DESC
#undef AT_LOADQ
#undef AT_LOADKV
#undef AT_TILE2FRAG
#undef AT_LOADQFRAG
#undef AT_STEP
#undef AT_ZERO
}
#undef AT_QBLOCK
#undef AT_COMBINE
enum { PH_PROLOGUE = 0, PH_FFN_IN_0, PH_FFN_OUT_0, PH_RNN_IN, PH_RNN_MID, PH_RNN_OUT, PH_FFN_IN_1, PH_FFN_OUT_1,
       PH_FFN_IN_2, PH_FFN_OUT_2, PH_QKV, PH_ATTN, PH_WO, PH_FFN_IN_3, PH_FFN_OUT_3, NPHASE };

__global__ void __launch_bounds__(NWAVES * 64, 2) fwd_kernel(Args args) {
    extern __shared__ __attribute__((aligned(16))) unsigned char lds_raw[];
    Ctx C; C.lds = (LAS unsigned char*)lds_raw; C.tid = threadIdx.x; C.lane = C.tid & 63; C.wave = __builtin_amdgcn_readfirstlane(C.tid >> 6);
    C.G = gridDim.x; { const int bx = blockIdx.x; C.vcu = (C.G % 8 == 0) ? (bx % 8) * (C.G / 8) + bx / 8 : bx; }
    C.ws = args.ws;
    volatile LAS unsigned* MISC = (volatile LAS unsigned*)(C.lds + MISC_OFF);
    if (C.tid < 32) ((LAS unsigned*)(C.lds + MISC_OFF))[C.tid] = 0u;
    __syncthreads();
    unsigned* ctl = (unsigned*)args.ws;
    XcdBarrier bar; bar.bar = ctl + CW_BAR; bar.x = 0; bar.st = nullptr;
    const bool multi = (args.ph_hi - args.ph_lo) > 1;
    if (multi) bar = xcd_barrier_post(ctl + CW_BAR, MISC + 8);
    for (int ph = args.ph_lo; ph < args.ph_hi; ++ph) {
        for (int rep = ((DUP_MASK >> ph) & 1u) ? DUP_N : 0; rep >= 0; --rep) {
        const bool dry = rep > 0;
        { int t_ = threadIdx.x; asm volatile("" : "+v"(t_)); C.tid = t_; C.lane = t_ & 63; }
        unsigned char* ws = args.ws;
        C.ws = ws; float* ssq = (float*)(ws + WS_SSQ); bf16* xb = (bf16*)(ws + WS_XB);
        switch (ph) {
        case PH_PROLOGUE: p_prologue(C, args); break;
        case PH_FFN_IN_0: case PH_FFN_IN_1: case PH_FFN_IN_2: case PH_FFN_IN_3: {
            if (!dry && ph != PH_FFN_IN_3) { const int f = (ph == PH_FFN_IN_0) ? 1 : (ph == PH_FFN_IN_1) ? 8 : 10, l = (ph == PH_FFN_IN_0) ? 4 : (ph == PH_FFN_IN_1) ? 10 : 12; spare_convert(C, args, f, l, (M / 256) * (2 * FF / 256)); }
            const bf16* Bt = (ph == PH_FFN_IN_3) ? (const bf16*)args.out : (const bf16*)(ws + (ph == PH_FFN_IN_0 ? WS_WIN0 : ph == PH_FFN_IN_1 ? WS_WIN1 : WS_WIN2));
            bf16* act = (bf16*)(ws + (ph == PH_FFN_IN_3 ? WS_ACT3 : WS_ACT));
            pg8::Gemm g{xb, Bt, M, 2 * FF, D}; pg8::StaticOrder S; S.init(M, 2 * FF, C.G, (int)blockIdx.x);
            fill_rstd(C.lds, S, ssq, C.tid);
            EpiSwiGLU E{(const LAS float*)(C.lds + RSTD_OFF), act, dry ? DUP_SKIP_EPI : 0};
            pg8::gemm_phase<EpiSwiGLU, pg8::StaticOrder, true, true>(C.lds, g, S, E);
        } break;
        case PH_FFN_OUT_0: case PH_FFN_OUT_1: case PH_FFN_OUT_2: case PH_FFN_OUT_3: case PH_RNN_OUT: case PH_WO: {
            const bf16* A; const bf16* Bt; int K; float scale = 0.5f; const float* xin = args.out;
            if (ph == PH_FFN_OUT_0) { A = (const bf16*)(ws + WS_ACT); Bt = (const bf16*)(ws + WS_WOUT0); K = FF; xin = args.in[I_X]; }
            else if (ph == PH_FFN_OUT_1) { A = (const bf16*)(ws + WS_ACT); Bt = (const bf16*)(ws + WS_WOUT1); K = FF; }
            else if (ph == PH_FFN_OUT_2) { A = (const bf16*)(ws + WS_ACT); Bt = (const bf16*)(ws + WS_WOUT2); K = FF; }
            else if (ph == PH_FFN_OUT_3) { A = (const bf16*)(ws + WS_ACT3); Bt = (const bf16*)(ws + WS_WOUT3); K = FF; }
            else if (ph == PH_RNN_OUT) { A = (const bf16*)(ws + WS_Y); Bt = (const bf16*)(ws + WS_WROUT); K = DRNN; scale = 1.f; }
            else { A = (const bf16*)args.out + (size_t)8 * 1024 * 1024; Bt = (const bf16*)(ws + WS_WO); K = D; scale = 1.f; }
            if (dry && ph != PH_FFN_OUT_0) scale = 0.f;
            float* xo = args.out;
#if RESID_BF16
            if (ph != PH_FFN_OUT_0) xin = nullptr;
            if (ph != PH_FFN_OUT_3 || dry) xo = nullptr;
#endif
            pg8::Gemm g{A, Bt, M, D, K}; pg8::StaticOrder S; S.init(M, D, C.G, (int)blockIdx.x);
            EpiRes E{xin, xo, xb, ssq, scale, dry && DUP_SKIP_EPI};
            pg8::gemm_phase<EpiRes, pg8::StaticOrder, false, true>(C.lds, g, S, E);
        } break;
        case PH_RNN_IN: {
            if (!dry) spare_convert(C, args, 7, 8, (M / 256) * (2 * DRNN / 256));
            pg8::Gemm g{xb, (const bf16*)(ws + WS_WRIN), M, 2 * DRNN, D}; pg8::StaticOrder S; S.init(M, 2 * DRNN, C.G, (int)blockIdx.x);
            fill_rstd(C.lds, S, ssq, C.tid);
            EpiRnnIn E{(const LAS float*)(C.lds + RSTD_OFF), (bf16*)(ws + WS_G), (bf16*)(ws + WS_U)};
            pg8::gemm_phase<EpiRnnIn, pg8::StaticOrder, true, true>(C.lds, g, S, E);
        } break;
        case PH_RNN_MID: p_rnn_mid(C, args); break;
        case PH_QKV: {
            pg8::Gemm g{xb, (const bf16*)(ws + WS_WQKV), M, NQKV, D}; pg8::StaticOrder S; S.init(M, NQKV, C.G, (int)blockIdx.x);
            if (C.tid < 128) ((LAS float*)(C.lds + GAIN_OFF))[C.tid] = (C.tid < 64) ? args.in[I_QGAIN][C.tid] * (0.125f * LOG2E) : args.in[I_KGAIN][C.tid - 64];
            fill_rstd(C.lds, S, ssq, C.tid);
            EpiQKV E{(const LAS float*)(C.lds + RSTD_OFF), (const LAS float*)(C.lds + GAIN_OFF), (bf16*)(ws + WS_QKV), dry && DUP_SKIP_EPI};
            pg8::gemm_phase<EpiQKV, pg8::StaticOrder, true, true>(C.lds, g, S, E);
        } break;
        case PH_ATTN: if (!dry) p_attn(C, (bf16*)args.out + (size_t)8 * 1024 * 1024); break;
        default: break;
        }
        if (dry || ph + 1 < args.ph_hi) xcd_barrier(bar);
        if (ph == 0 && !dry) for (int eb = 0; eb < DUP_EXTRA_BARRIERS; ++eb) xcd_barrier(bar);
        }
    }
}

extern "C" void kernel_launch(void* const* d_in, const int* in_sizes, int n_in, void* d_out, int out_size, void* d_ws, size_t ws_size, hipStream_t stream) {
    static int grid = 0;
    if (grid == 0) {
        if (n_in != 18 || in_sizes[0] != M * D || out_size != M * D || ws_size < WS_END) { fprintf(stderr, "kernel_launch: unexpected shapes (n_in %d, in0 %d, out %d, ws %zu)\n", n_in, n_in > 0 ? in_sizes[0] : -1, out_size, ws_size); grid = -1; return; }
        int dev = 0, cus = 0, per_cu = 0;
        if (hipGetDevice(&dev) != hipSuccess || hipDeviceGetAttribute(&cus, hipDeviceAttributeMultiprocessorCount, dev) != hipSuccess) { fprintf(stderr, "kernel_launch: device query failed\n"); grid = -1; return; }
        if (hipFuncSetAttribute((const void*)fwd_kernel, hipFuncAttributeMaxDynamicSharedMemorySize, LDS_BYTES) != hipSuccess) { fprintf(stderr, "kernel_launch: hipFuncSetAttribute failed\n"); grid = -1; return; }
        if (hipOccupancyMaxActiveBlocksPerMultiprocessor(&per_cu, (const void*)fwd_kernel, NWAVES * 64, LDS_BYTES) != hipSuccess || per_cu < 1) { fprintf(stderr, "kernel_launch: occupancy query says %d blocks per CU\n", per_cu); (void)hipGetLastError(); grid = -1; return; }
        grid = cus;
    }
    if (grid < 0) return;
    if (hipMemsetAsync(d_ws, 0, CTL_ZERO_BYTES, stream) != hipSuccess) { fprintf(stderr, "kernel_launch: memset failed\n"); return; }
    Args a{};
    for (int i = 0; i < 18; ++i) a.in[i] = (const float*)d_in[i];
    a.out = (float*)d_out; a.ws = (unsigned char*)d_ws;
#if SINGLE_LAUNCH
    a.ph_lo = 0; a.ph_hi = NPHASE;
    hipLaunchKernelGGL(fwd_kernel, dim3(grid), dim3(NWAVES * 64), LDS_BYTES, stream, a);
#else
    for (int ph = 0; ph < NPHASE; ++ph) { a.ph_lo = ph; a.ph_hi = ph + 1; hipLaunchKernelGGL(fwd_kernel, dim3(grid), dim3(NWAVES * 64), LDS_BYTES, stream, a); }
#endif
}
```

Measured before the change: 1.650 ms.

## Process two query blocks per K/V sweep in dilated attention groups 0 and 1

For dilation groups 0 and 1, attention now handles two adjacent 32-row query blocks in one pass over the shared key/value window. Each loaded K/V tile serves both blocks, and the step count drops from six to four. The relative-position bias table is now stored as four shifted copies so a lane can fetch its biases as vector LDS loads. Cross-half reductions use v_permlane32_swap instead of shuffles. Thread and lane ids are rebuilt with mbcnt rather than threadIdx, and the unused duplicate-phase probe machinery is removed. The cost is more accumulator registers per wave and more complex bias indexing.

```diff
diff --git a/kernel.hip b/kernel.hip
--- a/kernel.hip
+++ b/kernel.hip
@@ -4,10 +4,6 @@
 
 #ifndef SINGLE_LAUNCH
 #define SINGLE_LAUNCH 1
-#define DUP_MASK 0u
-#define DUP_N 1
-#define DUP_EXTRA_BARRIERS 0
-#define DUP_SKIP_EPI 0
 #endif
 
 namespace pg8 {
@@ -40,10 +36,11 @@
 
 __device__ __forceinline__ unsigned cvt_pk_bf16(float lo, float hi) { unsigned r; asm volatile("v_cvt_pk_bf16_f32 %0, %1, %2" : "=v"(r) : "v"(lo), "v"(hi)); return r; }
 
+__device__ __forceinline__ int fresh_lane() { int l; asm volatile("v_mbcnt_lo_u32_b32 %0, -1, 0\n\tv_mbcnt_hi_u32_b32 %0, -1, %0" : "=v"(l)); return l; }
 template <class Epi, class Sched, bool ALIGN_EPI = false, bool SP2 = false>
-__device__ __forceinline__ void gemm_phase(PG8_LAS unsigned char* lds, const Gemm g, const Sched& S, const Epi& E) {
-    int tid_ = threadIdx.x; asm volatile("" : "+v"(tid_));
-    const int tid = tid_, wid = __builtin_amdgcn_readfirstlane(tid >> 6), lane = tid & 63, wr = wid >> 2, wc = wid & 3, fr = lane & 15, fq = lane >> 4;
+__device__ __forceinline__ void gemm_phase(PG8_LAS unsigned char* lds, const Gemm g, const Sched& S, const Epi& E, const int wave_) {
+    int tid_ = wave_ * 64 + fresh_lane();
+    const int tid = tid_, wid = wave_, lane = tid & 63, wr = wid >> 2, wc = wid & 3, fr = lane & 15, fq = lane >> 4;
     const int K = g.K, nt = K / BK;
     unsigned voffA, voffB;
     { int R, C; stage_rc(tid * 16, R, C); const int Rb = Epi::PERM ? ((R & ~31) + perm32(R & 31)) : R; voffA = (unsigned)(R * K + C) * 2u; voffB = (unsigned)(Rb * K + C) * 2u; }
@@ -188,17 +185,17 @@
 constexpr size_t WS_WQKV = 37 * MiB;
 constexpr size_t WS_QKV = 55 * MiB;
 constexpr size_t QKV_SLAB = (size_t)M * 1024 * 2;
-constexpr size_t WS_LSE = 343 * MiB;
-constexpr size_t WS_END = 352 * MiB;
+constexpr size_t WS_TAIL = 343 * MiB;
+constexpr size_t WS_END = 349 * MiB;
 constexpr size_t WS_WIN0 = 55 * MiB, WS_WOUT0 = 66 * MiB, WS_WIN1 = 72 * MiB, WS_WOUT1 = 83 * MiB, WS_WIN2 = 89 * MiB, WS_WOUT2 = 100 * MiB;
 constexpr size_t WS_WRIN = 106 * MiB, WS_WROUT = 111 * MiB, WS_WA = 114 * MiB, WS_WX = 114 * MiB + 512 * 1024;
 constexpr size_t WS_ACT = 115 * MiB;
 constexpr size_t WS_G = 203 * MiB, WS_U = 243 * MiB, WS_Y = 283 * MiB;
 constexpr size_t WS_ATT = WS_QKV + 3 * QKV_SLAB;
-constexpr size_t WS_WOUT3 = 346 * MiB;
+constexpr size_t WS_WOUT3 = WS_TAIL;
 constexpr size_t WS_ACT3 = WS_QKV;
-static_assert(WS_Y + (size_t)M * DRNN * 2 <= WS_LSE && WS_ACT + (size_t)M * FF * 2 <= WS_G && WS_WX + 327680 <= WS_ACT, "ws map");
-static_assert(WS_QKV + 9 * QKV_SLAB == WS_LSE && WS_LSE + (size_t)3 * M * 16 * 4 <= WS_WOUT3 && WS_WOUT3 + (size_t)D * FF * 2 <= WS_END && RESID_BF16 == 1, "ws map");
+static_assert(WS_Y + (size_t)M * DRNN * 2 <= WS_TAIL && WS_ACT + (size_t)M * FF * 2 <= WS_G && WS_WX + 327680 <= WS_ACT, "ws map");
+static_assert(WS_QKV + 9 * QKV_SLAB == WS_TAIL && WS_WOUT3 + (size_t)D * FF * 2 <= WS_END && RESID_BF16 == 1, "ws map");
 constexpr int CW_BAR = 4096;
 
 constexpr int RING_BYTES = 131072;
@@ -221,9 +218,9 @@
 #define XB_SPIN(cond, bar) do { unsigned _sp = 0; while (cond) { __builtin_amdgcn_s_sleep(1); \
     if ((++_sp & 255u) == 0u) { if (xb_ld(&(bar)[XB_TMO])) break; if (_sp > XB_SPIN_CAP) { atomicAdd(&(bar)[XB_TMO], 1u); break; } } } } while (0)
 struct XcdBarrier { unsigned* bar; unsigned x; volatile LAS unsigned* st; };
-__device__ __forceinline__ XcdBarrier xcd_barrier_post(unsigned* bar, volatile LAS unsigned* st) {
+__device__ __forceinline__ XcdBarrier xcd_barrier_post(unsigned* bar, volatile LAS unsigned* st, const int tid) {
     XcdBarrier b; b.bar = bar; b.x = xb_xcc_id(); b.st = st;
-    if (threadIdx.x == 0) (void)xb_add(&bar[XB_XCNT(b.x)], 1u);
+    if (tid == 0) (void)xb_add(&bar[XB_XCNT(b.x)], 1u);
     return b;
 }
 __device__ __forceinline__ void xcd_barrier_complete(unsigned* bar, unsigned x, unsigned& nloc, unsigned& nx) {
@@ -239,10 +236,10 @@
     }
     nloc = mine > 0u ? mine : 1u; nx = cnt > 0u ? cnt : 1u;
 }
-__device__ __forceinline__ void xcd_barrier(const XcdBarrier& b) {
+__device__ __forceinline__ void xcd_barrier(const XcdBarrier& b, const int tid) {
     asm volatile("s_waitcnt vmcnt(0)" ::: "memory");
     __syncthreads();
-    if (threadIdx.x == 0) {
+    if (tid == 0) {
         unsigned* bar = b.bar;
         __builtin_amdgcn_s_waitcnt(0);
         unsigned nloc = b.st[0], nx = b.st[1];
@@ -300,9 +297,8 @@
 }
 struct EpiSwiGLU {
     static constexpr bool PERM = true;
-    const LAS float* rtab; bf16* act; int skip;
+    const LAS float* rtab; bf16* act;
     __device__ __forceinline__ void operator()(const f32x4 (&acc)[2][2][4][2], const Unit& u, int ui, int wr, int wc, int fr, int fq) const {
-        if (skip == 1) return;
 #pragma unroll
         for (int ai = 0; ai < 2; ++ai)
 #pragma unroll
@@ -316,7 +312,7 @@
                     for (int e = 0; e < 2; ++e) { const f32x2 g = (f32x2){acc[ai][0][m][n][2 * e], acc[ai][0][m][n][2 * e + 1]} * rs, up = (f32x2){acc[ai][1][m][n][2 * e], acc[ai][1][m][n][2 * e + 1]} * rs;
                         v[n * 2 + e] = silu_mul_pk(g, up); }
                 v4u w; w.x = pg8::cvt_pk_bf16(v[0].x, v[0].y); w.y = pg8::cvt_pk_bf16(v[1].x, v[1].y); w.z = pg8::cvt_pk_bf16(v[2].x, v[2].y); w.w = pg8::cvt_pk_bf16(v[3].x, v[3].y);
-                if (skip != 2 || w.x == 0x7fc17fc1u) *(v4u*)(act + (size_t)row * FF + u.pn * 128 + wc * 32 + 8 * fq) = w;
+                *(v4u*)(act + (size_t)row * FF + u.pn * 128 + wc * 32 + 8 * fq) = w;
             }
     }
 };
@@ -325,9 +321,8 @@
 #endif
 struct EpiRes {
     static constexpr bool PERM = true;
-    const float* xin; float* xout; bf16* xb; float* ssq; float scale; bool skip;
+    const float* xin; float* xout; bf16* xb; float* ssq; float scale;
     __device__ __forceinline__ void operator()(const f32x4 (&acc)[2][2][4][2], const Unit& u, int ui, int wr, int wc, int fr, int fq) const {
-        if (skip) return;
         if (xin) run<true>(acc, u, wr, wc, fr, fq); else run<false>(acc, u, wr, wc, fr, fq);
     }
     template <bool F32IN> __device__ __forceinline__ void run(const f32x4 (&acc)[2][2][4][2], const Unit& u, int wr, int wc, int fr, int fq) const {
@@ -392,9 +387,8 @@
 };
 struct EpiQKV {
     static constexpr bool PERM = true;
-    const LAS float* rtab; const LAS float* gtab; bf16* qkv; bool skip;
+    const LAS float* rtab; const LAS float* gtab; bf16* qkv;
     __device__ __forceinline__ void operator()(const f32x4 (&acc)[2][2][4][2], const Unit& u, int ui, int wr, int wc, int fr, int fq) const {
-        if (skip) return;
         const int hs = u.pn * 4 + wc, kind = hs / 48, gh = hs - kind * 48, g = gh >> 4, h = gh & 15, l2d = 2 * g;
         bf16* slab = qkv + (size_t)(kind * 3 + g) * ((size_t)M * 1024);
         f32x4 gv[2][2];
@@ -692,23 +686,27 @@
     else { __syncthreads(); convert_mats(C, a, 4, 7, (int)blockIdx.x * NWAVES + wave, C.G * NWAVES); }
 }
 struct AttnUnit { const bf16* qrows; const bf16* kres; const bf16* vres; int l0, kb_lo, eoff; };
-__device__ __forceinline__ AttnUnit attn_unit(const bf16* QKV, int g, int bh, int llin0) {
+__device__ __forceinline__ AttnUnit attn_unit(const bf16* QKV, int g, int bh, int llin0, bool dbl) {
     AttnUnit u; const size_t SLAB = (size_t)M * 1024; const int L = SEQ >> (2 * g);
-    u.l0 = llin0 & (L - 1); u.kb_lo = (u.l0 - 128) > 0 ? (u.l0 - 128) : 0; u.eoff = g * 192;
+    u.l0 = llin0 & (L - 1); { const int lo_ = u.l0 - (dbl ? 160 : 128); u.kb_lo = lo_ > 0 ? lo_ : 0; } u.eoff = g * 192;
     u.qrows = QKV + (size_t)g * SLAB + ((size_t)bh * SEQ + llin0) * HD;
     u.kres = u.qrows + 3 * SLAB - (size_t)u.l0 * HD; u.vres = u.qrows + 6 * SLAB - (size_t)u.l0 * HD;
     return u;
 }
 typedef __bf16 bf16x2n __attribute__((ext_vector_type(2)));
 __device__ __forceinline__ unsigned cvtpk_n(float lo, float hi) { const f32x2 v = {lo, hi}; return __builtin_bit_cast(unsigned, __builtin_convertvector(v, bf16x2n)); }
-constexpr int AT_VT = 0, AT_EXT = 8 * 8192, AT_LACC = AT_EXT + 3 * 192 * 4, AT_OACC = AT_EXT + 4608;
+__device__ __forceinline__ float xhalf_max(float x) { float a = x, b = x; asm("s_nop 1\n\tv_permlane32_swap_b32 %0, %1\n\tv_max_f32 %0, %0, %1" : "+v"(a), "+v"(b)); return a; }
+__device__ __forceinline__ float xhalf_sum(float x) { float a = x, b = x; asm("s_nop 1\n\tv_permlane32_swap_b32 %0, %1\n\tv_add_f32 %0, %0, %1" : "+v"(a), "+v"(b)); return a; }
+constexpr int AT_VT = 0, AT_EXT = 8 * 8192, AT_LACC = AT_EXT + 4 * 592 * 4, AT_OACC = AT_LACC + 2048;
 static_assert(AT_LACC + 512 * 4 <= AT_OACC && AT_OACC + 512 * 128 <= MISC_OFF, "attention LDS map");
 #define AT_QBLOCK(QF, O0, O1, MROW, LSUM, EB) do { \
+        const LAS f32x4* bp_ = (const LAS f32x4*)(ext + (EB)); \
+        const f32x4 bq_[4] = {bp_[0], bp_[-2], bp_[-4], bp_[-6]};               \
         f32x16 p_; _Pragma("unroll") for (int e = 0; e < 16; ++e) p_[e] = 0.f; \
         _Pragma("unroll") for (int s_ = 0; s_ < 4; ++s_) p_ = __builtin_amdgcn_mfma_f32_32x32x16_bf16(kf[s_], QF[s_], p_, 0, 0, 0); \
         float bm_ = -1e30f; \
-        _Pragma("unroll") for (int e = 0; e < 16; ++e) { p_[e] += ext[(EB) - ((e & 3) + 8 * (e >> 2))]; bm_ = fmaxf(bm_, p_[e]); } \
-        bm_ = fmaxf(bm_, __shfl_xor(bm_, 32)); \
+        _Pragma("unroll") for (int e = 0; e < 16; ++e) { p_[e] += bq_[e >> 2][3 - (e & 3)]; bm_ = fmaxf(bm_, p_[e]); } \
+        bm_ = xhalf_max(bm_); \
         const float mn_ = fmaxf(MROW, bm_), alpha_ = __builtin_amdgcn_exp2f(MROW - mn_); MROW = mn_; \
         float ps_ = 0.f; \
         _Pragma("unroll") for (int e = 0; e < 16; ++e) { p_[e] = __builtin_amdgcn_exp2f(p_[e] - mn_); ps_ += p_[e]; } \
@@ -722,7 +720,7 @@
             O1 = __builtin_amdgcn_mfma_f32_32x32x16_bf16((bf16x8v){a10_[0], a10_[1], a10_[2], a10_[3], a11_[0], a11_[1], a11_[2], a11_[3]}, pf_, O1, 0, 0, 0); } \
     } while (0)
 #define AT_COMBINE(MODE, O0, O1, MROW, LSUM, TL) do { \
-        const float ltot_ = LSUM + __shfl_xor(LSUM, 32), inv_ = 1.f / ltot_, lse_ = MROW + log2f(ltot_); const int tl_ = (TL); \
+        const float ltot_ = xhalf_sum(LSUM), inv_ = 1.f / ltot_, lse_ = MROW + log2f(ltot_); const int tl_ = (TL); \
         LAS unsigned char* orow_ = C.lds + AT_OACC + tl_ * 128; LAS float* lacc_ = (LAS float*)(C.lds + AT_LACC); \
         float wo_ = 0.f, wn_ = inv_; \
         if (MODE != 0) { const float lo_ = lacc_[tl_], mx_ = fmaxf(lo_, lse_), eo_ = __builtin_amdgcn_exp2f(lo_ - mx_), en_ = __builtin_amdgcn_exp2f(lse_ - mx_), rs_ = 1.f / (eo_ + en_); \
@@ -749,25 +747,29 @@
 #define AT_TILE2FRAG(RAW, OFS, FR) do { _Pragma("unroll") for (int i_ = 0; i_ < 4; ++i_) *(LAS v4u*)(kt + (8 * i_ + crow8) * 128 + ((cch ^ crow8) << 4)) = RAW[(OFS) + i_]; \
         _Pragma("unroll") for (int s_ = 0; s_ < 4; ++s_) FR[s_] = *(const LAS bf16x8v*)(kt + r32 * 128 + (((2 * s_ + hh) ^ (r32 & 7)) << 4)); } while (0)
 #define AT_LOADQFRAG(U, ROW0, FR) do { v4u q_[4]; _Pragma("unroll") for (int i_ = 0; i_ < 4; ++i_) q_[i_] = *(const v4u*)((U).qrows + ((ROW0) + 8 * i_ + crow8) * HD + cch * 8); AT_TILE2FRAG(q_, 0, FR); } while (0)
-#define AT_STEP(KB, USEA, USEB) do { const int kb_ = (KB); \
-            v4u vv[4], kraw[4]; bf16x8v kf[4]; \
-            _Pragma("unroll") for (int i = 0; i < 4; ++i) { vv[i] = vvn[i]; kraw[i] = kfn[i]; } \
-            if (kb_ - 32 >= cu.kb_lo) { AT_LOADKV(cu, kb_ - 32); } else if (has_next) { AT_LOADKV(nu, nu.l0); AT_LOADQ(nu); } \
-            _Pragma("unroll") for (int i = 0; i < 4; ++i) *(LAS v4u*)(vt + (cch >> 2) * 2048 + (8 * i + crow8) * 64 + (cch & 3) * 16) = vv[i]; \
-            AT_TILE2FRAG(kraw, 0, kf); \
-            const int ebA = cu.eoff + cu.l0 + r32 - kb_ - 4 * hh + 32;            \
-            if (USEA) { AT_QBLOCK(qfA, oA0, oA1, mA, lA, ebA); } \
+#define AT_STEP(KB) do { const int kb_ = (KB); \
+            bf16x8v kf[4]; \
+            if (dbl && kb_ == cu.l0 - 32) AT_TILE2FRAG(qraw, 0, qfY);            \
+            _Pragma("unroll") for (int i = 0; i < 4; ++i) *(LAS v4u*)(vt + (cch >> 2) * 2048 + (8 * i + crow8) * 64 + (cch & 3) * 16) = vvn[i]; \
+            AT_TILE2FRAG(kfn, 0, kf); \
+            {   const bool instep_ = (kb_ - 32 >= cu.kb_lo);                     \
+                const bf16* kblk_ = instep_ ? cu.kres + (size_t)(kb_ - 32) * HD : nu.kres + (size_t)nu.l0 * HD; const bf16* vblk_ = instep_ ? cu.vres + (size_t)(kb_ - 32) * HD : nu.vres + (size_t)nu.l0 * HD; \
+                _Pragma("unroll") for (int i_ = 0; i_ < 4; ++i_) { vvn[i_] = *(const v4u*)(vblk_ + (8 * i_ + crow8) * HD + cch * 8); kfn[i_] = *(const v4u*)(kblk_ + (8 * i_ + crow8) * HD + cch * 8); } \
+                if (!instep_) AT_LOADQ(nu, 0); else if (dbl && kb_ == cu.l0) AT_LOADQ(cu, -32); } \
+            const int ebX = cu.eoff + cu.l0 + r32 - kb_ - 4 * hh + 32 - 3 + 591 * ((r32 + 1) & 3);     \
+            if (kb_ >= cu.l0 - 128) { AT_QBLOCK(qfX, oX0, oX1, mX, lX, ebX); } \
+            if (dbl && kb_ < cu.l0) { AT_QBLOCK(qfY, oY0, oY1, mY, lY, ebX - 32); } \
         } while (0)
 #define AT_ZERO(O0, O1, MR, LS) do { _Pragma("unroll") for (int e = 0; e < 16; ++e) { O0[e] = 0.f; O1[e] = 0.f; } MR = -1e30f; LS = 0.f; } while (0)
-#define AT_DESC(V, STEP, U) do { const int v_ = (V), st_ = (STEP), bh_ = (v_ >> 1) & 127, sx_ = ((v_ & 1) << 1) | (v_ >> 8), s_ = (sx_ == 0) ? 0 : (sx_ == 1) ? 3 : (sx_ == 2) ? 1 : 2, g_ = st_ >> 1, j_ = st_ & 1; \
+#define AT_DESC(V, STEP, U) do { const int v_ = (V), st_ = (STEP), bh_ = (v_ >> 1) & 127, sx_ = ((v_ & 1) << 1) | (v_ >> 8), s_ = (sx_ == 0) ? 0 : (sx_ == 1) ? 3 : (sx_ == 2) ? 1 : 2, g_ = st_ < 2 ? st_ : 2, j_ = st_ < 2 ? 1 : st_ - 2; \
         const int ll_ = (g_ == 0) ? 512 * s_ + 64 * wave + 32 * j_ : (g_ == 1) ? (wave >> 1) * 512 + 128 * s_ + 64 * (wave & 1) + 32 * j_ : (2 * wave + j_) * 128 + 32 * s_; \
-        U = attn_unit(QKV, g_, bh_, ll_); } while (0)
-#define AT_LOADQ(U) do { _Pragma("unroll") for (int i_ = 0; i_ < 4; ++i_) qraw[i_] = *(const v4u*)((U).qrows + (8 * i_ + crow8) * HD + cch * 8); } while (0)
+        U = attn_unit(QKV, g_, bh_, ll_, st_ < 2); } while (0)
+#define AT_LOADQ(U, R0) do { _Pragma("unroll") for (int i_ = 0; i_ < 4; ++i_) qraw[i_] = *(const v4u*)((U).qrows + ((R0) + 8 * i_ + crow8) * HD + cch * 8); } while (0)
     const int total = BATCH * NHEAD * 4;
     if ((int)blockIdx.x >= total) return;
     AttnUnit nu; v4u qraw[4];
     {   const int lane = C.lane, crow8 = lane >> 3, cch = lane & 7;
-        AT_DESC(blockIdx.x, 0, nu); AT_LOADKV(nu, nu.l0); AT_LOADQ(nu); }
+        AT_DESC(blockIdx.x, 0, nu); AT_LOADKV(nu, nu.l0); AT_LOADQ(nu, 0); }
     for (int v = blockIdx.x; v < total; v += C.G) {
         int tid = C.tid; asm volatile("" : "+v"(tid));
         const int lane = tid & 63, r32 = lane & 31, hh = lane >> 5;
@@ -776,21 +778,23 @@
         const int bh = (v >> 1) & 127, sidx = ((v & 1) << 1) | (v >> 8), s = (sidx == 0) ? 0 : (sidx == 1) ? 3 : (sidx == 2) ? 1 : 2, h = bh & 15;
         const int row0 = (bh >> 4) * SEQ + 512 * s;
         __syncthreads();
-        for (int i = tid; i < 3 * 192; i += 512) { const int g = i / 192, dist = i - g * 192 - 32; ext[i] = (dist >= 0 && dist <= 128) ? bt[(g * 16 + h) * 132 + dist] : -1e30f; }
+        for (int i = tid; i < 4 * 576; i += 512) { const int c = i / 576, rem = i - c * 576, g = rem / 192, dist = rem - g * 192 + c - 32; ext[i + 16 * c] = (dist >= 0 && dist <= 128) ? bt[(g * 16 + h) * 132 + dist] : -1e30f; }
         __syncthreads();
-        f32x16 oA0, oA1; float mA, lA; bf16x8v qfA[4];
+        f32x16 oX0, oX1, oY0, oY1; float mX, lX, mY, lY; bf16x8v qfX[4], qfY[4];
 #pragma unroll 1
-        for (int step = 0; step < 6; ++step) {
-            const int g = step >> 1, j = step & 1;
-            const int tl = (g == 0) ? 64 * wave + 32 * j + r32 : (g == 1) ? 256 * (wave & 1) + (wave >> 1) + 4 * (32 * j + r32) : 16 * r32 + 2 * wave + j;
+        for (int step = 0; step < 4; ++step) {
+            const int g = step < 2 ? step : 2, jx = step < 2 ? 1 : step - 2; const bool dbl = step < 2;
             const AttnUnit cu = nu;
-            const bool has_next = (step < 5) || (v + C.G < total);
-            if (has_next) { if (step < 5) AT_DESC(v, step + 1, nu); else AT_DESC(v + C.G, 0, nu); }
-            AT_TILE2FRAG(qraw, 0, qfA);
-            AT_ZERO(oA0, oA1, mA, lA);
-            for (int kb = cu.l0; kb >= cu.kb_lo; kb -= 32) AT_STEP(kb, true, false);
-            AT_COMBINE(g, oA0, oA1, mA, lA, tl);
-            if (j == 1 && g < 2) __syncthreads();
+            const bool has_next = (step < 3) || (v + C.G < total);
+            if (has_next) { if (step < 3) AT_DESC(v, step + 1, nu); else AT_DESC(v + C.G, 0, nu); }
+            AT_TILE2FRAG(qraw, 0, qfX);
+            AT_ZERO(oX0, oX1, mX, lX); AT_ZERO(oY0, oY1, mY, lY);
+            for (int kb = cu.l0; kb >= cu.kb_lo; kb -= 32) AT_STEP(kb);
+            int t32 = tid & 31; asm volatile("" : "+v"(t32));
+            const int tlX = (g == 0) ? 64 * wave + 32 * jx + t32 : (g == 1) ? 256 * (wave & 1) + (wave >> 1) + 4 * (32 * jx + t32) : 16 * t32 + 2 * wave + jx;
+            const int tlY = (g == 0) ? tlX - 32 : tlX - 128;
+            AT_COMBINE(g, oX0, oX1, mX, lX, tlX);
+            if (dbl) { AT_COMBINE(g, oY0, oY1, mY, lY, tlY); __syncthreads(); }
         }
     }
 #undef AT_DESC
@@ -808,7 +812,7 @@
 
 __global__ void __launch_bounds__(NWAVES * 64, 2) fwd_kernel(Args args) {
     extern __shared__ __attribute__((aligned(16))) unsigned char lds_raw[];
-    Ctx C; C.lds = (LAS unsigned char*)lds_raw; C.tid = threadIdx.x; C.lane = C.tid & 63; C.wave = __builtin_amdgcn_readfirstlane(C.tid >> 6);
+    Ctx C; C.lds = (LAS unsigned char*)lds_raw; C.wave = __builtin_amdgcn_readfirstlane((int)threadIdx.x >> 6); C.lane = pg8::fresh_lane(); C.tid = C.wave * 64 + C.lane;
     C.G = gridDim.x; { const int bx = blockIdx.x; C.vcu = (C.G % 8 == 0) ? (bx % 8) * (C.G / 8) + bx / 8 : bx; }
     C.ws = args.ws;
     volatile LAS unsigned* MISC = (volatile LAS unsigned*)(C.lds + MISC_OFF);
@@ -817,23 +821,22 @@
     unsigned* ctl = (unsigned*)args.ws;
     XcdBarrier bar; bar.bar = ctl + CW_BAR; bar.x = 0; bar.st = nullptr;
     const bool multi = (args.ph_hi - args.ph_lo) > 1;
-    if (multi) bar = xcd_barrier_post(ctl + CW_BAR, MISC + 8);
+    if (multi) bar = xcd_barrier_post(ctl + CW_BAR, MISC + 8, C.tid);
     for (int ph = args.ph_lo; ph < args.ph_hi; ++ph) {
-        for (int rep = ((DUP_MASK >> ph) & 1u) ? DUP_N : 0; rep >= 0; --rep) {
-        const bool dry = rep > 0;
-        { int t_ = threadIdx.x; asm volatile("" : "+v"(t_)); C.tid = t_; C.lane = t_ & 63; }
+        {
+        { const int l_ = pg8::fresh_lane(); C.lane = l_; C.tid = C.wave * 64 + l_; }
         unsigned char* ws = args.ws;
         C.ws = ws; float* ssq = (float*)(ws + WS_SSQ); bf16* xb = (bf16*)(ws + WS_XB);
         switch (ph) {
         case PH_PROLOGUE: p_prologue(C, args); break;
         case PH_FFN_IN_0: case PH_FFN_IN_1: case PH_FFN_IN_2: case PH_FFN_IN_3: {
-            if (!dry && ph != PH_FFN_IN_3) { const int f = (ph == PH_FFN_IN_0) ? 1 : (ph == PH_FFN_IN_1) ? 8 : 10, l = (ph == PH_FFN_IN_0) ? 4 : (ph == PH_FFN_IN_1) ? 10 : 12; spare_convert(C, args, f, l, (M / 256) * (2 * FF / 256)); }
+            if (ph != PH_FFN_IN_3) { const int f = (ph == PH_FFN_IN_0) ? 1 : (ph == PH_FFN_IN_1) ? 8 : 10, l = (ph == PH_FFN_IN_0) ? 4 : (ph == PH_FFN_IN_1) ? 10 : 12; spare_convert(C, args, f, l, (M / 256) * (2 * FF / 256)); }
             const bf16* Bt = (ph == PH_FFN_IN_3) ? (const bf16*)args.out : (const bf16*)(ws + (ph == PH_FFN_IN_0 ? WS_WIN0 : ph == PH_FFN_IN_1 ? WS_WIN1 : WS_WIN2));
             bf16* act = (bf16*)(ws + (ph == PH_FFN_IN_3 ? WS_ACT3 : WS_ACT));
             pg8::Gemm g{xb, Bt, M, 2 * FF, D}; pg8::StaticOrder S; S.init(M, 2 * FF, C.G, (int)blockIdx.x);
             fill_rstd(C.lds, S, ssq, C.tid);
-            EpiSwiGLU E{(const LAS float*)(C.lds + RSTD_OFF), act, dry ? DUP_SKIP_EPI : 0};
-            pg8::gemm_phase<EpiSwiGLU, pg8::StaticOrder, true, true>(C.lds, g, S, E);
+            EpiSwiGLU E{(const LAS float*)(C.lds + RSTD_OFF), act};
+            pg8::gemm_phase<EpiSwiGLU, pg8::StaticOrder, true, true>(C.lds, g, S, E, C.wave);
         } break;
         case PH_FFN_OUT_0: case PH_FFN_OUT_1: case PH_FFN_OUT_2: case PH_FFN_OUT_3: case PH_RNN_OUT: case PH_WO: {
             const bf16* A; const bf16* Bt; int K; float scale = 0.5f; const float* xin = args.out;
@@ -843,36 +846,34 @@
             else if (ph == PH_FFN_OUT_3) { A = (const bf16*)(ws + WS_ACT3); Bt = (const bf16*)(ws + WS_WOUT3); K = FF; }
             else if (ph == PH_RNN_OUT) { A = (const bf16*)(ws + WS_Y); Bt = (const bf16*)(ws + WS_WROUT); K = DRNN; scale = 1.f; }
             else { A = (const bf16*)args.out + (size_t)8 * 1024 * 1024; Bt = (const bf16*)(ws + WS_WO); K = D; scale = 1.f; }
-            if (dry && ph != PH_FFN_OUT_0) scale = 0.f;
             float* xo = args.out;
 #if RESID_BF16
             if (ph != PH_FFN_OUT_0) xin = nullptr;
-            if (ph != PH_FFN_OUT_3 || dry) xo = nullptr;
+            if (ph != PH_FFN_OUT_3) xo = nullptr;
 #endif
             pg8::Gemm g{A, Bt, M, D, K}; pg8::StaticOrder S; S.init(M, D, C.G, (int)blockIdx.x);
-            EpiRes E{xin, xo, xb, ssq, scale, dry && DUP_SKIP_EPI};
-            pg8::gemm_phase<EpiRes, pg8::StaticOrder, false, true>(C.lds, g, S, E);
+            EpiRes E{xin, xo, xb, ssq, scale};
+            pg8::gemm_phase<EpiRes, pg8::StaticOrder, false, true>(C.lds, g, S, E, C.wave);
         } break;
         case PH_RNN_IN: {
-            if (!dry) spare_convert(C, args, 7, 8, (M / 256) * (2 * DRNN / 256));
+            spare_convert(C, args, 7, 8, (M / 256) * (2 * DRNN / 256));
             pg8::Gemm g{xb, (const bf16*)(ws + WS_WRIN), M, 2 * DRNN, D}; pg8::StaticOrder S; S.init(M, 2 * DRNN, C.G, (int)blockIdx.x);
             fill_rstd(C.lds, S, ssq, C.tid);
             EpiRnnIn E{(const LAS float*)(C.lds + RSTD_OFF), (bf16*)(ws + WS_G), (bf16*)(ws + WS_U)};
-            pg8::gemm_phase<EpiRnnIn, pg8::StaticOrder, true, true>(C.lds, g, S, E);
+            pg8::gemm_phase<EpiRnnIn, pg8::StaticOrder, true, true>(C.lds, g, S, E, C.wave);
         } break;
         case PH_RNN_MID: p_rnn_mid(C, args); break;
         case PH_QKV: {
             pg8::Gemm g{xb, (const bf16*)(ws + WS_WQKV), M, NQKV, D}; pg8::StaticOrder S; S.init(M, NQKV, C.G, (int)blockIdx.x);
             if (C.tid < 128) ((LAS float*)(C.lds + GAIN_OFF))[C.tid] = (C.tid < 64) ? args.in[I_QGAIN][C.tid] * (0.125f * LOG2E) : args.in[I_KGAIN][C.tid - 64];
             fill_rstd(C.lds, S, ssq, C.tid);
-            EpiQKV E{(const LAS float*)(C.lds + RSTD_OFF), (const LAS float*)(C.lds + GAIN_OFF), (bf16*)(ws + WS_QKV), dry && DUP_SKIP_EPI};
-            pg8::gemm_phase<EpiQKV, pg8::StaticOrder, true, true>(C.lds, g, S, E);
+            EpiQKV E{(const LAS float*)(C.lds + RSTD_OFF), (const LAS float*)(C.lds + GAIN_OFF), (bf16*)(ws + WS_QKV)};
+            pg8::gemm_phase<EpiQKV, pg8::StaticOrder, true, true>(C.lds, g, S, E, C.wave);
         } break;
-        case PH_ATTN: if (!dry) p_attn(C, (bf16*)args.out + (size_t)8 * 1024 * 1024); break;
+        case PH_ATTN: p_attn(C, (bf16*)args.out + (size_t)8 * 1024 * 1024); break;
         default: break;
         }
-        if (dry || ph + 1 < args.ph_hi) xcd_barrier(bar);
-        if (ph == 0 && !dry) for (int eb = 0; eb < DUP_EXTRA_BARRIERS; ++eb) xcd_barrier(bar);
+        if (ph + 1 < args.ph_hi) xcd_barrier(bar, C.wave * 64 + pg8::fresh_lane());
         }
     }
 }
```

Measured after the change: 1.646 ms (median of 3 runs). No clear change (-0.2%).
